# Optimization experiments

Measured on AMD Instinct MI355X. Metric: run time of the kernel, lower is better.

The kernel has to match this reference:

```python
"""Hybrid recurrent decoder trunk: one inference step serving two request groups with shared weights.

Layer pattern (DEPTH layers, sandwich RMSNorm around every sub-layer):
  even layers: one combined input projection -> [HGRN2 heads (A) | RWKV-7 heads (B)] -> concat -> one output projection
  odd layers:  one combined input projection -> [retention heads (C) | RG-LRU channel blocks (D)] -> concat -> one output projection
  every layer: SwiGLU channel mixer
All token mixers are causal recurrences; no softmax attention, so no K/V cache and no page table.

Inputs:
  x_prompt (BATCH, SEQ, D_MODEL)            new sequences, positions 0..SEQ-1
  x_sample (DEC_BATCH, DEC_SEQ, D_MODEL)    new tokens at positions PAST_LEN..PAST_LEN+DEC_SEQ-1
  state_hgrn       (N_EVEN, DEC_BATCH, H_A, DK_A, DV_A)   HGRN2 matrix state
  state_rwkv       (N_EVEN, DEC_BATCH, H_B, N_B, N_B)     RWKV-7 matrix state [value idx, key idx]
  state_rwkv_shift (N_EVEN, DEC_BATCH, D_RWKV_PROJ)       last projected RWKV row (token shift)
  state_ret        (N_ODD, DEC_BATCH, H_C, DK_C, DV_C)    retention matrix state
  state_rglru_conv (N_ODD, DEC_BATCH, CONV_W-1, D_D)      last conv-input rows of the RG-LRU branch
  state_rglru_h    (N_ODD, DEC_BATCH, D_D)                RG-LRU hidden state
  followed by the weights.

Returns the tuple
  (y_prompt (BATCH,SEQ,D_MODEL), y_sample (DEC_BATCH,DEC_SEQ,D_MODEL),
   hgrn_p, hgrn_s, rwkv_p, rwkv_s, shift_p, shift_s, ret_p, ret_s, conv_p, conv_s, h_p, h_s)
where *_p has the layout of the matching state input with leading (layer, BATCH) dims (final states
left by the prompt) and *_s has leading (layer, DEC_BATCH) dims (states after the DEC_SEQ new tokens).
"""
import math
import jax
import jax.numpy as jnp
from jax import lax
import numpy as np

D_MODEL = 2048
BATCH = 4
SEQ = 2048
DEPTH = 4
DEC_BATCH = 128
DEC_SEQ = 8
PAST_LEN = 16384

N_EVEN = (DEPTH + 1) // 2
N_ODD = DEPTH // 2

D_A = D_MODEL // 2
HGRN_EXPAND = 128
H_A = D_A // HGRN_EXPAND
DK_A = HGRN_EXPAND
DV_A = D_A // H_A
D_B = D_MODEL // 2
N_B = 64
H_B = D_B // N_B
R_W = 64
R_A = 64
R_G = 128
D_RWKV_PROJ = 3 * D_B + R_W + R_A + R_G
D_IN_EVEN = 4 * D_A + D_RWKV_PROJ
D_C = D_MODEL // 2
H_C = 4
DK_C = D_C // H_C
DV_C = D_C // H_C
D_D = D_MODEL // 2
H_D = 4
BW_D = D_D // H_D
CONV_W = 4
LRU_C = 8.0
D_IN_ODD = 4 * D_C + 2 * D_D
D_FF = ((8 * D_MODEL + 3 * 256 - 1) // (3 * 256)) * 256

CHUNK = 64
RMS_EPS = 1e-6
GN_EPS = 64e-5
TINY = 1e-30


def rms_norm(x, w, eps=RMS_EPS):
    xf = x.astype(jnp.float32)
    y = xf * lax.rsqrt(jnp.mean(xf * xf, axis=-1, keepdims=True) + eps)
    return (y * w.astype(jnp.float32)).astype(x.dtype)


def split_cols(z, widths):
    idx = np.cumsum(widths)[:-1].tolist()
    return jnp.split(z, idx, axis=-1)


def to_heads(z, nh):
    b, t, _ = z.shape
    return z.reshape(b, t, nh, -1).transpose(0, 2, 1, 3)


def from_heads(o):
    b, h, t, d = o.shape
    return o.transpose(0, 2, 1, 3).reshape(b, t, h * d)


def head_rms(o):
    return o * lax.rsqrt(jnp.mean(o * o, axis=-1, keepdims=True) + RMS_EPS)


def chunked_gated_linear(q, k, v, log_decay, s0):
    '''Chunkwise form of S_t = diag(exp(g_t)) S_{t-1} + k_t v_t^T,  o_t = S_t^T q_t.
    q, k: (B,H,T,dk); v: (B,H,T,dv); log_decay g: (B,H,T,dk) or (B,H,T,1); s0: (B,H,dk,dv).
    Exact per token; chunks only group positions. Returns o (B,H,T,dv) f32 and S_T f32.'''
    bsz, nh, T, _ = q.shape
    dv = v.shape[-1]
    c = math.gcd(T, CHUNK)
    nc = T // c
    f32 = jnp.float32

    def blocks(a):
        a = a.astype(f32).reshape(bsz, nh, nc, c, a.shape[-1])
        return jnp.moveaxis(a, 2, 0)

    causal = jnp.tril(jnp.ones((c, c), dtype=bool))
    scalar_decay = log_decay.shape[-1] == 1

    def step(s, blk):
        qc, kc, vc, gc = blk
        b = jnp.cumsum(gc, axis=2)
        b_last = b[:, :, -1:, :]
        if scalar_decay:
            diff = b[:, :, :, None, 0] - b[:, :, None, :, 0]
            dec = jnp.where(causal, jnp.exp(jnp.where(causal, diff, 0.0)), 0.0)
            att = jnp.einsum('bhtd,bhsd->bhts', qc, kc) * dec
        else:
            diff = b[:, :, :, None, :] - b[:, :, None, :, :]
            cm = causal[:, :, None]
            dec = jnp.where(cm, jnp.exp(jnp.where(cm, diff, 0.0)), 0.0)
            att = jnp.einsum('bhtd,bhsd,bhtsd->bhts', qc, kc, dec)
        o = jnp.einsum('bhts,bhsv->bhtv', att, vc) + jnp.einsum('bhtd,bhdv->bhtv', qc * jnp.exp(b), s)
        s = jnp.exp(b_last[:, :, 0, :, None]) * s + jnp.einsum('bhsd,bhsv->bhdv', kc * jnp.exp(b_last - b), vc)
        return s, o

    s_fin, o = lax.scan(step, s0.astype(f32), (blocks(q), blocks(k), blocks(v), blocks(log_decay)))
    o = jnp.moveaxis(o, 0, 2).reshape(bsz, nh, T, dv)
    return o, s_fin


def rwkv7_scan(r, w, k, v, kk, a, s0):
    '''Per-token RWKV-7 state update S = S diag(w) + (S(-kk)) (kk*a)^T + v k^T, y = S r.
    Inputs (B,T,H,N) f32; s0 (B,H,N,N) indexed [value, key].'''
    xs = tuple(jnp.moveaxis(t, 1, 0) for t in (r, w, k, v, kk, a))

    def step(s, inp):
        r_t, w_t, k_t, v_t, kk_t, a_t = inp
        sa = jnp.einsum('bhij,bhj->bhi', s, -kk_t)
        s = (s * w_t[:, :, None, :] + sa[..., None] * (kk_t * a_t)[:, :, None, :]
             + v_t[..., None] * k_t[:, :, None, :])
        return s, jnp.einsum('bhij,bhj->bhi', s, r_t)

    s_fin, ys = lax.scan(step, s0.astype(jnp.float32), xs)
    return jnp.moveaxis(ys, 0, 1), s_fin


def linear_scan(a, b, h0):
    '''h_t = a_t * h_{t-1} + b_t over axis 1, starting from h0. a, b: (B,T,D).'''
    b = b.at[:, 0].add(a[:, 0] * h0)

    def combine(l, r):
        a_l, b_l = l
        a_r, b_r = r
        return a_l * a_r, a_r * b_l + b_r

    _, h = lax.associative_scan(combine, (a, b), axis=1)
    return h


def hgrn_lower_bounds(lb_raw):
    pr = jax.nn.softmax(lb_raw.astype(jnp.float32), axis=0)
    return jnp.cumsum(pr, axis=0) - pr[0]


def retention_rotary(pos):
    angle = 1.0 / (10000.0 ** jnp.linspace(0.0, 1.0, DK_C // 2, dtype=jnp.float32))
    angle = jnp.repeat(angle, 2)
    ang = pos.astype(jnp.float32)[:, None] * angle[None, :]
    return jnp.sin(ang), jnp.cos(ang)


def theta_shift(x, sin, cos):
    x1 = x[..., ::2]
    x2 = x[..., 1::2]
    rot = jnp.stack((-x2, x1), axis=-1).reshape(x.shape)
    return x * cos[None, :, None, :] + rot * sin[None, :, None, :]


def swiglu(h, w_in, w_out):
    u = jnp.einsum('btd,df->btf', h, w_in)
    gt, up = jnp.split(u, 2, axis=-1)
    return jnp.einsum('btf,fd->btd', jax.nn.silu(gt) * up, w_out)


def even_mixer(h, lb, s_hgrn, s_rwkv, s_shift, p, j):
    f32 = jnp.float32
    bsz, T, _ = h.shape
    z = jnp.einsum('btd,de->bte', h, p['w_in_even'][j])
    z_a, z_b = z[..., :4 * D_A], z[..., 4 * D_A:]
    q, f_logit, i, g = split_cols(z_a, [D_A] * 4)
    zf = f_logit.astype(f32)
    fg = lb + (1.0 - lb) * jax.nn.sigmoid(zf)
    log_f = jnp.log(jnp.maximum(fg, TINY))
    k_a = (1.0 - lb) * jax.nn.sigmoid(-zf)
    o_a, s_hgrn_new = chunked_gated_linear(to_heads(jax.nn.silu(q), H_A), to_heads(k_a, H_A),
                                           to_heads(i, H_A), to_heads(log_f, H_A), s_hgrn)
    o_a = head_rms(o_a) * p['hgrn_norm_w'][j][:, None, :]
    o_a = from_heads(o_a) * jax.nn.silu(g.astype(f32))
    prev = jnp.concatenate([s_shift[:, None, :].astype(z_b.dtype), z_b[:, :-1]], axis=1)
    zs = z_b + (prev - z_b) * p['rwkv_mu'][j]
    shift_new = z_b[:, -1]
    r, kb, v, wl, al, gl = split_cols(zs, [D_B, D_B, D_B, R_W, R_A, R_G])
    w_log = -jnp.exp(-jax.nn.softplus(-(p['rwkv_w0'][j] + jnp.tanh(wl) @ p['rwkv_w2'][j]).astype(f32)) - 0.5)
    decay = jnp.exp(w_log)
    a = jax.nn.sigmoid((p['rwkv_a0'][j] + al @ p['rwkv_a2'][j]).astype(f32))
    gate = (jax.nn.sigmoid(gl) @ p['rwkv_g2'][j]).astype(f32)
    hs = (bsz, T, H_B, N_B)
    r = r.astype(f32).reshape(hs)
    kb = kb.astype(f32).reshape(hs)
    v = v.astype(f32).reshape(hs)
    a = a.reshape(hs)
    decay = decay.reshape(hs)
    kk = kb * p['rwkv_k_k'][j].reshape(H_B, N_B)
    kk = kk / jnp.maximum(jnp.sqrt(jnp.sum(kk * kk, axis=-1, keepdims=True)), 1e-12)
    kb = kb * (1.0 + (a - 1.0) * p['rwkv_k_a'][j].reshape(H_B, N_B))
    y, s_rwkv_new = rwkv7_scan(r, decay, kb, v, kk, a, s_rwkv)
    mean = jnp.mean(y, axis=-1, keepdims=True)
    var = jnp.mean(jnp.square(y - mean), axis=-1, keepdims=True)
    y = ((y - mean) * lax.rsqrt(var + GN_EPS) * p['rwkv_ln_w'][j].reshape(H_B, N_B)
         + p['rwkv_ln_b'][j].reshape(H_B, N_B))
    y = y + jnp.sum(r * kb * p['rwkv_r_k'][j], axis=-1, keepdims=True) * v
    o_b = y.reshape(bsz, T, D_B) * gate
    o = jnp.concatenate([o_a, o_b], axis=-1).astype(h.dtype)
    out = jnp.einsum('bte,ed->btd', o, p['w_out_even'][j])
    return out, s_hgrn_new, s_rwkv_new, shift_new


def odd_mixer(h, pos, s_ret, s_conv, s_h, p, j):
    f32 = jnp.float32
    bsz, T, _ = h.shape
    z = jnp.einsum('btd,de->bte', h, p['w_in_odd'][j])
    q, k, v, g, y_br, x_br = split_cols(z, [D_C] * 4 + [D_D] * 2)
    sin, cos = retention_rotary(pos)
    qh = theta_shift(q.astype(f32).reshape(bsz, T, H_C, DK_C), sin, cos).transpose(0, 2, 1, 3)
    kh = (theta_shift(k.astype(f32).reshape(bsz, T, H_C, DK_C), sin, cos) * DK_C ** -0.5).transpose(0, 2, 1, 3)
    log_gamma = jnp.log1p(-jnp.exp2(-5.0 - jnp.arange(H_C, dtype=f32)))
    lg = jnp.broadcast_to(log_gamma[None, :, None, None], (bsz, H_C, T, 1))
    o_c, s_ret_new = chunked_gated_linear(qh, kh, to_heads(v, H_C), lg, s_ret)
    o_c = from_heads(head_rms(o_c)) * jax.nn.silu(g.astype(f32))
    buf = jnp.concatenate([s_conv.astype(x_br.dtype), x_br], axis=1)
    conv_new = buf[:, -(CONV_W - 1):]
    cw = p['conv_w'][j]
    xc = p['conv_b'][j] + sum(cw[m] * buf[:, m:m + T] for m in range(CONV_W))
    xc = xc.astype(f32)
    xb = xc.reshape(bsz, T, H_D, BW_D)
    rg = jax.nn.sigmoid(jnp.einsum('bthi,hij->bthj', xb, p['rglru_wa'][j]).reshape(bsz, T, D_D) + p['rglru_ba'][j])
    ig = jax.nn.sigmoid(jnp.einsum('bthi,hij->bthj', xb, p['rglru_wx'][j]).reshape(bsz, T, D_D) + p['rglru_bx'][j])
    log_a = -LRU_C * rg * jax.nn.softplus(-p['rglru_lambda'][j].astype(f32))
    a = jnp.exp(log_a)
    mult = jnp.where((pos == 0)[None, :, None], 1.0, jnp.sqrt(-jnp.expm1(2.0 * log_a)))
    hseq = linear_scan(a, mult * ig * xc, s_h.astype(f32))
    h_new = hseq[:, -1]
    o_d = hseq * jax.nn.gelu(y_br.astype(f32), approximate=True)
    o = jnp.concatenate([o_c, o_d], axis=-1).astype(h.dtype)
    out = jnp.einsum('bte,ed->btd', o, p['w_out_odd'][j])
    return out, s_ret_new, conv_new, h_new


def run_trunk(x, pos0, st_hgrn, st_rwkv, st_shift, st_ret, st_conv, st_h, p):
    T = x.shape[1]
    pos = pos0 + jnp.arange(T, dtype=jnp.int32)
    lbs = hgrn_lower_bounds(p['hgrn_lb_raw'])
    n_hgrn, n_rwkv, n_shift, n_ret, n_conv, n_h = [], [], [], [], [], []
    for l in range(DEPTH):
        hn = rms_norm(x, p['norm_mix_pre'][l])
        j = l // 2
        if l % 2 == 0:
            mix, sa, sb, sh = even_mixer(hn, lbs[j], st_hgrn[j], st_rwkv[j], st_shift[j], p, j)
            n_hgrn.append(sa.astype(st_hgrn.dtype))
            n_rwkv.append(sb.astype(st_rwkv.dtype))
            n_shift.append(sh.astype(st_shift.dtype))
        else:
            mix, sc, scv, shh = odd_mixer(hn, pos, st_ret[j], st_conv[j], st_h[j], p, j)
            n_ret.append(sc.astype(st_ret.dtype))
            n_conv.append(scv.astype(st_conv.dtype))
            n_h.append(shh.astype(st_h.dtype))
        x = x + rms_norm(mix, p['norm_mix_post'][l])
        hn = rms_norm(x, p['norm_ffn_pre'][l])
        x = x + rms_norm(swiglu(hn, p['w_ffn_in'][l], p['w_ffn_out'][l]), p['norm_ffn_post'][l])
    return x, (jnp.stack(n_hgrn), jnp.stack(n_rwkv), jnp.stack(n_shift),
               jnp.stack(n_ret), jnp.stack(n_conv), jnp.stack(n_h))


def zero_state(s, batch):
    return jnp.zeros((s.shape[0], batch) + s.shape[2:], s.dtype)


def setup_inputs(seed: int = 0) -> dict:
    key = jax.random.key(seed)
    keys = list(jax.random.split(key, 48))
    f32 = jnp.float32

    def nk():
        return keys.pop()

    def dense(shape, fan_in, s=1.0):
        return jax.random.normal(nk(), shape, f32) * (s * fan_in ** -0.5)

    def gain(shape):
        return 1.0 + 0.05 * jax.random.normal(nk(), shape, f32)

    def small(shape, s=0.02):
        return s * jax.random.normal(nk(), shape, f32)

    u = jax.random.uniform(nk(), (N_ODD, D_D), f32, 0.81, 0.998)
    sl = u ** (1.0 / LRU_C)
    lam = jnp.log(sl) - jnp.log1p(-sl)
    return {
        'x_prompt': jax.random.normal(nk(), (BATCH, SEQ, D_MODEL), f32),
        'x_sample': jax.random.normal(nk(), (DEC_BATCH, DEC_SEQ, D_MODEL), f32),
        'state_hgrn': 0.5 * jax.random.normal(nk(), (N_EVEN, DEC_BATCH, H_A, DK_A, DV_A), f32),
        'state_rwkv': 0.3 * jax.random.normal(nk(), (N_EVEN, DEC_BATCH, H_B, N_B, N_B), f32),
        'state_rwkv_shift': jax.random.normal(nk(), (N_EVEN, DEC_BATCH, D_RWKV_PROJ), f32),
        'state_ret': 0.1 * jax.random.normal(nk(), (N_ODD, DEC_BATCH, H_C, DK_C, DV_C), f32),
        'state_rglru_conv': jax.random.normal(nk(), (N_ODD, DEC_BATCH, CONV_W - 1, D_D), f32),
        'state_rglru_h': 0.5 * jax.random.normal(nk(), (N_ODD, DEC_BATCH, D_D), f32),
        'norm_mix_pre': gain((DEPTH, D_MODEL)),
        'norm_mix_post': gain((DEPTH, D_MODEL)),
        'norm_ffn_pre': gain((DEPTH, D_MODEL)),
        'norm_ffn_post': gain((DEPTH, D_MODEL)),
        'w_in_even': dense((N_EVEN, D_MODEL, D_IN_EVEN), D_MODEL),
        'w_out_even': dense((N_EVEN, D_A + D_B, D_MODEL), D_A + D_B),
        'hgrn_lb_raw': jax.random.normal(nk(), (N_EVEN, D_A), f32),
        'hgrn_norm_w': gain((N_EVEN, H_A, DV_A)),
        'rwkv_mu': jax.random.uniform(nk(), (N_EVEN, D_RWKV_PROJ), f32),
        'rwkv_w0': jax.random.uniform(nk(), (N_EVEN, D_B), f32, -5.0, 1.0),
        'rwkv_w2': dense((N_EVEN, R_W, D_B), R_W, 0.5),
        'rwkv_a0': small((N_EVEN, D_B), 0.1),
        'rwkv_a2': dense((N_EVEN, R_A, D_B), R_A, 0.5),
        'rwkv_g2': dense((N_EVEN, R_G, D_B), R_G),
        'rwkv_k_k': 0.85 + small((N_EVEN, D_B), 0.05),
        'rwkv_k_a': gain((N_EVEN, D_B)),
        'rwkv_r_k': small((N_EVEN, H_B, N_B), 0.1),
        'rwkv_ln_w': gain((N_EVEN, D_B)),
        'rwkv_ln_b': small((N_EVEN, D_B)),
        'w_in_odd': dense((N_ODD, D_MODEL, D_IN_ODD), D_MODEL),
        'w_out_odd': dense((N_ODD, D_C + D_D, D_MODEL), D_C + D_D),
        'conv_w': dense((N_ODD, CONV_W, D_D), CONV_W),
        'conv_b': small((N_ODD, D_D)),
        'rglru_wa': dense((N_ODD, H_D, BW_D, BW_D), BW_D),
        'rglru_ba': small((N_ODD, D_D)),
        'rglru_wx': dense((N_ODD, H_D, BW_D, BW_D), BW_D),
        'rglru_bx': small((N_ODD, D_D)),
        'rglru_lambda': lam,
        'w_ffn_in': dense((DEPTH, D_MODEL, 2 * D_FF), D_MODEL),
        'w_ffn_out': dense((DEPTH, D_FF, D_MODEL), D_FF),
    }


def reference(x_prompt, x_sample, state_hgrn, state_rwkv, state_rwkv_shift, state_ret,
              state_rglru_conv, state_rglru_h, norm_mix_pre, norm_mix_post, norm_ffn_pre,
              norm_ffn_post, w_in_even, w_out_even, hgrn_lb_raw, hgrn_norm_w, rwkv_mu, rwkv_w0,
              rwkv_w2, rwkv_a0, rwkv_a2, rwkv_g2, rwkv_k_k, rwkv_k_a, rwkv_r_k, rwkv_ln_w,
              rwkv_ln_b, w_in_odd, w_out_odd, conv_w, conv_b, rglru_wa, rglru_ba, rglru_wx,
              rglru_bx, rglru_lambda, w_ffn_in, w_ffn_out):
    p = dict(norm_mix_pre=norm_mix_pre, norm_mix_post=norm_mix_post, norm_ffn_pre=norm_ffn_pre,
             norm_ffn_post=norm_ffn_post, w_in_even=w_in_even, w_out_even=w_out_even,
             hgrn_lb_raw=hgrn_lb_raw, hgrn_norm_w=hgrn_norm_w, rwkv_mu=rwkv_mu, rwkv_w0=rwkv_w0,
             rwkv_w2=rwkv_w2, rwkv_a0=rwkv_a0, rwkv_a2=rwkv_a2, rwkv_g2=rwkv_g2,
             rwkv_k_k=rwkv_k_k, rwkv_k_a=rwkv_k_a, rwkv_r_k=rwkv_r_k, rwkv_ln_w=rwkv_ln_w,
             rwkv_ln_b=rwkv_ln_b, w_in_odd=w_in_odd, w_out_odd=w_out_odd, conv_w=conv_w,
             conv_b=conv_b, rglru_wa=rglru_wa, rglru_ba=rglru_ba, rglru_wx=rglru_wx,
             rglru_bx=rglru_bx, rglru_lambda=rglru_lambda, w_ffn_in=w_ffn_in, w_ffn_out=w_ffn_out)
    bp = x_prompt.shape[0]
    y_prompt, st_p = run_trunk(x_prompt, 0,
                               zero_state(state_hgrn, bp), zero_state(state_rwkv, bp),
                               zero_state(state_rwkv_shift, bp), zero_state(state_ret, bp),
                               zero_state(state_rglru_conv, bp), zero_state(state_rglru_h, bp), p)
    y_sample, st_s = run_trunk(x_sample, PAST_LEN, state_hgrn, state_rwkv, state_rwkv_shift,
                               state_ret, state_rglru_conv, state_rglru_h, p)
    hgrn_p, rwkv_p, shift_p, ret_p, conv_p, h_p = st_p
    hgrn_s, rwkv_s, shift_s, ret_s, conv_s, h_s = st_s
    return (y_prompt, y_sample, hgrn_p, hgrn_s, rwkv_p, rwkv_s, shift_p, shift_s,
            ret_p, ret_s, conv_p, conv_s, h_p, h_s)
```

## Files before the change

kernel.hip:

```cpp
#include <hip/hip_runtime.h>
#include <cstdio>
#include <cstdint>
namespace pg8 {
#define PG8_LAS __attribute__((address_space(3)))
typedef unsigned short bf16_t;
typedef short bf16x8 __attribute__((ext_vector_type(8)));
typedef float f32x4 __attribute__((ext_vector_type(4)));
typedef unsigned u32x4 __attribute__((ext_vector_type(4)));
constexpr int BM = 256, BK = 64, HALF = 128, HTB = HALF * BK * 2  , STAGE_BYTES = 8 * HTB, NXCD = 8, WGM = 8;

__host__ __device__ __forceinline__ int lds_byte(int r, int c) { const int st = (r >> 4) * 2 + (c >> 5), rr = r & 15, cc = c & 31, ob = rr * 64 + cc * 2; return st * 1024 + (ob ^ (((ob >> 9) & 1) << 5)); }
__host__ __device__ __forceinline__ void stage_rc(int b, int& R, int& C) { const int st = b / 1024, sb = b % 1024, swz = sb ^ (((sb >> 9) & 1) << 5); R = (st >> 1) * 16 + swz / 64; C = (st & 1) * 32 + (swz % 64) / 2; }
__host__ __device__ __forceinline__ int perm32(int rho) { const int n = rho >> 4, i = rho & 15; return 8 * (i >> 2) + 4 * n + (i & 3); }

struct Unit { int pm, pn; };
struct Gemm { const bf16_t* A; const bf16_t* Bt; int M, N, K, lda, ldb, amask; };

struct StaticOrder {
    int nM, nN, nwg, G, c;
    __host__ __device__ void init(int M, int N, int G_, int c_) { nM = M / BM; nN = N / BM; nwg = nM * nN; G = G_; c = c_; }
    __host__ __device__ bool next(int i, Unit& u) const {
        const long L = (long)i * G + c; if (L >= nwg) return false;
        int wgid = (int)L; { const int q = nwg / NXCD, r = nwg % NXCD, xcd = wgid % NXCD, off = wgid / NXCD; wgid = (xcd < r ? xcd * (q + 1) : r * (q + 1) + (xcd - r) * q) + off; }
        const int nig = WGM * nN, gid = wgid / nig, fm = gid * WGM, gsz = (nM - fm) < WGM ? (nM - fm) : WGM;
        u.pm = fm + ((wgid % nig) % gsz); u.pn = (wgid % nig) / gsz; return true;
    }
    __device__ __forceinline__ void a_ready(const Unit&) const {}
    __device__ __forceinline__ void done(const Unit&) const {}
};

__device__ __forceinline__ unsigned cvt_pk_bf16(float lo, float hi) { unsigned r; asm volatile("v_cvt_pk_bf16_f32 %0, %1, %2" : "=v"(r) : "v"(lo), "v"(hi)); return r; }
typedef float f32x2 __attribute__((ext_vector_type(2)));
template <int ACT  > struct EpiBf16 {
    static constexpr bool PERM = true, AFTER_DRAIN = false; static_assert(ACT == 0, "EpiBf16: ACT is 0");
    bf16_t* O; int ldc; const float* bias; int split_cols; size_t split_stride; float scale0;
    __device__ __forceinline__ void operator()(const f32x4 (&acc)[2][2][4][2], const Unit& u, int wr, int wc, int fr, int fq) const {
        const int row0 = u.pm * BM + wr * 64 + fr; int colt = u.pn * BM; bf16_t* base = O;
        float sc = 1.f; if (split_cols) { const int t = colt / split_cols; base += (size_t)t * split_stride; colt -= t * split_cols; if (t == 0) sc = scale0; }
        const int col0 = colt + wc * 32 + 8 * fq, bcol0 = u.pn * BM + wc * 32 + 8 * fq;
        f32x4 bv[2][2];
#pragma unroll
        for (int bj = 0; bj < 2; ++bj)
#pragma unroll
            for (int n = 0; n < 2; ++n) bv[bj][n] = bias ? *(const f32x4*)(bias + bcol0 + bj * HALF + 4 * n) : (f32x4){0.f, 0.f, 0.f, 0.f};
#pragma unroll
        for (int ai = 0; ai < 2; ++ai)
#pragma unroll
            for (int m = 0; m < 4; ++m) { bf16_t* rowp = base + (size_t)(row0 + ai * HALF + m * 16) * ldc + col0;
#pragma unroll
                for (int bj = 0; bj < 2; ++bj) { f32x4 v0 = acc[ai][bj][m][0] + bv[bj][0], v1 = acc[ai][bj][m][1] + bv[bj][1];

                    v0 = v0 * sc; v1 = v1 * sc; u32x4 w; w.x = cvt_pk_bf16(v0[0], v0[1]); w.y = cvt_pk_bf16(v0[2], v0[3]); w.z = cvt_pk_bf16(v1[0], v1[1]); w.w = cvt_pk_bf16(v1[2], v1[3]);
                    *(u32x4*)(rowp + bj * HALF) = w; } }
    }
};


struct EpiF32 {
    static constexpr bool PERM = false, AFTER_DRAIN = false;
    float* C; int ldc; const float* bias;
    __device__ __forceinline__ void operator()(const f32x4 (&acc)[2][2][4][2], const Unit& u, int wr, int wc, int fr, int fq) const {
        const int row0 = u.pm * BM + wr * 64 + fr, col0 = u.pn * BM + wc * 32 + 4 * fq;
        f32x4 bv[2][2];
#pragma unroll
        for (int bj = 0; bj < 2; ++bj)
#pragma unroll
            for (int n = 0; n < 2; ++n) bv[bj][n] = bias ? *(const f32x4*)(bias + col0 + bj * HALF + n * 16) : (f32x4){0.f, 0.f, 0.f, 0.f};
#pragma unroll
        for (int ai = 0; ai < 2; ++ai)
#pragma unroll
            for (int m = 0; m < 4; ++m) { float* rowp = C + (size_t)(row0 + ai * HALF + m * 16) * ldc + col0;
#pragma unroll
                for (int bj = 0; bj < 2; ++bj)
#pragma unroll
                    for (int n = 0; n < 2; ++n) *(f32x4*)(rowp + bj * HALF + n * 16) = acc[ai][bj][m][n] + bv[bj][n]; }
    }
};
struct EpiSwiGLU {
    static constexpr bool PERM = true, AFTER_DRAIN = false;
    bf16_t* O; int ldc;
    __device__ __forceinline__ static float sw(float g, float u) { return g * u * __builtin_amdgcn_rcpf(1.0f + __builtin_amdgcn_exp2f(-1.44269504f * g)); }
    __device__ __forceinline__ void operator()(const f32x4 (&acc)[2][2][4][2], const Unit& u, int wr, int wc, int fr, int fq) const {
        const int row0 = u.pm * BM + wr * 64 + fr, col0 = u.pn * HALF + wc * 32 + 8 * fq;
#pragma unroll
        for (int ai = 0; ai < 2; ++ai)
#pragma unroll
            for (int m = 0; m < 4; ++m) { bf16_t* rowp = O + (size_t)(row0 + ai * HALF + m * 16) * ldc + col0;
                const f32x4 g0 = acc[ai][0][m][0], g1 = acc[ai][0][m][1], u0 = acc[ai][1][m][0], u1 = acc[ai][1][m][1];
                u32x4 w; w.x = cvt_pk_bf16(sw(g0[0], u0[0]), sw(g0[1], u0[1])); w.y = cvt_pk_bf16(sw(g0[2], u0[2]), sw(g0[3], u0[3]));
                w.z = cvt_pk_bf16(sw(g1[0], u1[0]), sw(g1[1], u1[1])); w.w = cvt_pk_bf16(sw(g1[2], u1[2]), sw(g1[3], u1[3]));
                *(u32x4*)rowp = w; }
    }
};
template <class Epi, class Sched, bool ALIGN_EPI = false, bool SP2 = false>
__device__ __forceinline__ void gemm_phase(PG8_LAS unsigned char* lds, const Gemm g, const Sched& S, const Epi& E) {
    int tid_ = threadIdx.x; asm volatile("" : "+v"(tid_)); const int tid = tid_, wid = __builtin_amdgcn_readfirstlane(tid >> 6), lane = tid & 63, wr = wid >> 2, wc = wid & 3, fr = lane & 15, fq = lane >> 4;
    const int K = g.K, nt = K / BK;
    unsigned voffA[2], voffB[2];
#pragma unroll
    for (int i = 0; i < 2; ++i) { int R, C; stage_rc(tid * 16 + i * 8192, R, C); const int Rb = Epi::PERM ? ((R & ~31) + perm32(R & 31)) : R;
        voffA[i] = (unsigned)(R * g.lda + C) * 2u; voffB[i] = (unsigned)(Rb * g.ldb + C) * 2u; }
    const size_t kstep = (size_t)(BK * 2);
    const size_t hstepA = (size_t)HALF * g.lda * 2, hstepB = (size_t)HALF * g.ldb * 2;
    const size_t tstepA = 2 * hstepA, tstepB = 2 * hstepB;
    const unsigned ldsw = (unsigned)wid * 1024u;
    const int aoff = lds_byte(wr * 64 + fr, fq * 8), boff = lds_byte(wc * 32 + fr, fq * 8);
#define PG8_SA(b, h) (((b) * 2 + (h)) * HTB)
#define PG8_SB(b, h) ((4 + (b) * 2 + (h)) * HTB)
#define PG8_STAGE(bufoff, gbase, voff) do { _Pragma("unroll") for (int _i = 0; _i < 2; ++_i) \
        __builtin_amdgcn_global_load_lds((const unsigned*)((const char*)(gbase) + (voff)[_i]), (PG8_LAS unsigned*)(lds + (bufoff) + ldsw + _i * 8192), 16, 0, 0); } while (0)
#define PG8_LDA(dst, b, h) do { _Pragma("unroll") for (int m = 0; m < 4; ++m) _Pragma("unroll") for (int k = 0; k < 2; ++k) dst[m][k] = *(const PG8_LAS bf16x8*)(lds + PG8_SA(b, h) + aoff + m * 2048 + k * 1024); } while (0)
#define PG8_LDB(dst, b, h) do { _Pragma("unroll") for (int n = 0; n < 2; ++n) _Pragma("unroll") for (int k = 0; k < 2; ++k) dst[n][k] = *(const PG8_LAS bf16x8*)(lds + PG8_SB(b, h) + boff + n * 2048 + k * 1024); } while (0)
#define PG8_MMA(ai, bj, At, Bt) do { __builtin_amdgcn_s_setprio(1); _Pragma("unroll") for (int m = 0; m < 4; ++m) _Pragma("unroll") for (int n = 0; n < 2; ++n) _Pragma("unroll") for (int k = 0; k < 2; ++k) \
        acc[ai][bj][m][n] = __builtin_amdgcn_mfma_f32_16x16x32_bf16(Bt[n][k], At[m][k], acc[ai][bj][m][n], 0, 0, 0); __builtin_amdgcn_s_setprio(0); } while (0)
#define PG8_WAIT_V(n) asm volatile("s_waitcnt vmcnt(" #n ")" ::: "memory")
#define PG8_WAIT_L(n) asm volatile("s_waitcnt lgkmcnt(" #n ")" ::: "memory")
#define PG8_BAR __builtin_amdgcn_s_barrier()
#define PG8_SCHED __builtin_amdgcn_sched_barrier(0)
    Unit cur, nxt; int ui = 0;
    if (!S.next(0, cur)) return;
    f32x4 acc[2][2][4][2];
#pragma unroll
    for (int a = 0; a < 2; ++a)
#pragma unroll
        for (int b = 0; b < 2; ++b)
#pragma unroll
            for (int m = 0; m < 4; ++m)
#pragma unroll
                for (int n = 0; n < 2; ++n) acc[a][b][m][n] = (f32x4){0.f, 0.f, 0.f, 0.f};
    bf16x8 At[4][2], B0[2][2], B1[2][2];
    const char* cA = (const char*)g.A + (size_t)cur.pm * tstepA + (size_t)((cur.pn & g.amask) * 512); const char* cB = (const char*)g.Bt + (size_t)cur.pn * tstepB;
    S.a_ready(cur);
    if constexpr (SP2) {
        PG8_STAGE(PG8_SB(0, 0), cB, voffB); PG8_STAGE(PG8_SB(0, 1), cB + hstepB, voffB); PG8_STAGE(PG8_SA(0, 0), cA, voffA); PG8_STAGE(PG8_SA(0, 1), cA + hstepA, voffA);
        if (wr == 1) PG8_BAR;
        PG8_WAIT_V(2); PG8_BAR;
        PG8_STAGE(PG8_SB(1, 0), cB + kstep, voffB); PG8_STAGE(PG8_SA(1, 0), cA + kstep, voffA); PG8_STAGE(PG8_SB(1, 1), cB + hstepB + kstep, voffB);
        PG8_WAIT_V(6); PG8_BAR;
    } else {
        PG8_STAGE(PG8_SB(0, 0), cB, voffB); PG8_STAGE(PG8_SA(0, 0), cA, voffA); PG8_STAGE(PG8_SB(0, 1), cB + hstepB, voffB); PG8_STAGE(PG8_SA(0, 1), cA + hstepA, voffA);
        if (wr == 1) PG8_BAR;
        PG8_WAIT_V(4); PG8_BAR;
        PG8_STAGE(PG8_SB(1, 0), cB + kstep, voffB); PG8_STAGE(PG8_SA(1, 0), cA + kstep, voffA); PG8_STAGE(PG8_SB(1, 1), cB + hstepB + kstep, voffB);
        PG8_WAIT_V(6); PG8_BAR;
    }
    for (;;) {
        const bool has_next = S.next(ui + 1, nxt);
        const char* nA = has_next ? (const char*)g.A + (size_t)nxt.pm * tstepA + (size_t)((nxt.pn & g.amask) * 512) : cA; const char* nB = has_next ? (const char*)g.Bt + (size_t)nxt.pn * tstepB : cB;
        for (int t = 0; t < nt; t += 2) {
            const bool last = (t == nt - 2);
            const char* a1 = cA + (size_t)(t + 1) * kstep;
            const char* a2 = last ? nA : cA + (size_t)(t + 2) * kstep; const char* b2 = last ? nB : cB + (size_t)(t + 2) * kstep;
            const char* a3 = a2 + kstep; const char* b3 = b2 + kstep;
            if (last && has_next) S.a_ready(nxt);
            if constexpr (SP2) {
            PG8_LDB(B0, 0, 0); PG8_LDB(B1, 0, 1); PG8_SCHED; PG8_LDA(At, 0, 0); PG8_STAGE(PG8_SA(1, 1), a1 + hstepA, voffA);
            PG8_WAIT_V(8); PG8_WAIT_L(0); PG8_BAR; PG8_MMA(0, 0, At, B0); PG8_MMA(0, 1, At, B1); PG8_BAR; PG8_SCHED;
            PG8_LDA(At, 0, 1); PG8_STAGE(PG8_SB(0, 0), b2, voffB); PG8_STAGE(PG8_SB(0, 1), b2 + hstepB, voffB); PG8_STAGE(PG8_SA(0, 0), a2, voffA);
            PG8_WAIT_V(8); PG8_WAIT_L(0); PG8_BAR; PG8_MMA(1, 0, At, B0); PG8_MMA(1, 1, At, B1); PG8_BAR; PG8_SCHED;
            PG8_LDB(B0, 1, 0); PG8_LDB(B1, 1, 1); PG8_SCHED; PG8_LDA(At, 1, 0); PG8_STAGE(PG8_SA(0, 1), a2 + hstepA, voffA);
            PG8_WAIT_V(8); PG8_WAIT_L(0); PG8_BAR; PG8_MMA(0, 0, At, B0); PG8_MMA(0, 1, At, B1); PG8_BAR; PG8_SCHED;
            PG8_LDA(At, 1, 1); PG8_STAGE(PG8_SB(1, 0), b3, voffB); PG8_STAGE(PG8_SB(1, 1), b3 + hstepB, voffB); PG8_STAGE(PG8_SA(1, 0), a3, voffA);
            PG8_WAIT_V(8); PG8_WAIT_L(0); PG8_BAR; PG8_MMA(1, 0, At, B0); PG8_MMA(1, 1, At, B1); PG8_BAR; PG8_SCHED;
            } else {
            PG8_LDB(B0, 0, 0); PG8_SCHED; PG8_LDA(At, 0, 0); PG8_STAGE(PG8_SA(1, 1), a1 + hstepA, voffA);
            PG8_WAIT_L(8); PG8_BAR; PG8_WAIT_L(0); PG8_MMA(0, 0, At, B0); PG8_BAR; PG8_SCHED;
            PG8_LDB(B1, 0, 1); PG8_STAGE(PG8_SB(0, 0), b2, voffB);
            PG8_BAR; PG8_WAIT_L(0); PG8_MMA(0, 1, At, B1); PG8_BAR;
            PG8_LDA(At, 0, 1); PG8_STAGE(PG8_SA(0, 0), a2, voffA);
            PG8_BAR; PG8_WAIT_L(0); PG8_MMA(1, 0, At, B0); PG8_BAR; PG8_SCHED;
            PG8_STAGE(PG8_SB(0, 1), b2 + hstepB, voffB);
            PG8_WAIT_V(6); PG8_BAR; PG8_MMA(1, 1, At, B1); PG8_BAR;
            PG8_LDB(B0, 1, 0); PG8_SCHED; PG8_LDA(At, 1, 0); PG8_STAGE(PG8_SA(0, 1), a2 + hstepA, voffA);
            PG8_WAIT_L(8); PG8_BAR; PG8_WAIT_L(0); PG8_MMA(0, 0, At, B0); PG8_BAR; PG8_SCHED;
            PG8_LDB(B1, 1, 1); PG8_STAGE(PG8_SB(1, 0), b3, voffB);
            PG8_BAR; PG8_WAIT_L(0); PG8_MMA(0, 1, At, B1); PG8_BAR;
            PG8_LDA(At, 1, 1); PG8_STAGE(PG8_SA(1, 0), a3, voffA);
            PG8_BAR; PG8_WAIT_L(0); PG8_MMA(1, 0, At, B0); PG8_BAR; PG8_SCHED;
            PG8_STAGE(PG8_SB(1, 1), b3 + hstepB, voffB);
            PG8_WAIT_V(6); PG8_BAR; PG8_MMA(1, 1, At, B1); PG8_BAR;
            }
        }
        if constexpr (ALIGN_EPI) { if (wr == 0) PG8_BAR; }
        if constexpr (!Epi::AFTER_DRAIN) { E(acc, cur, wr, wc, fr, fq); S.done(cur); }
        if (!has_next) break;
#pragma unroll
        for (int a = 0; a < 2; ++a)
#pragma unroll
            for (int b = 0; b < 2; ++b)
#pragma unroll
                for (int m = 0; m < 4; ++m)
#pragma unroll
                    for (int n = 0; n < 2; ++n) acc[a][b][m][n] = (f32x4){0.f, 0.f, 0.f, 0.f};
        cur = nxt; cA = nA; cB = nB; ++ui;
        if constexpr (ALIGN_EPI) { if (wr == 1) PG8_BAR; }
    }
    PG8_WAIT_V(0);
    if constexpr (!ALIGN_EPI) { if (wr == 0) PG8_BAR; }
    PG8_BAR;
    if constexpr (Epi::AFTER_DRAIN) { E.fused(acc, cur, wr, wc, fr, fq, lds, wid, lane); S.done(cur); }
#undef PG8_SA
#undef PG8_SB
#undef PG8_STAGE
#undef PG8_LDA
#undef PG8_LDB
#undef PG8_MMA
#undef PG8_WAIT_V
#undef PG8_WAIT_L
#undef PG8_BAR
#undef PG8_SCHED
}
}

constexpr int DM = 2048, NPB = 4, SEQ = 2048, NDB = 128, DSEQ = 8;
constexpr int MP = NPB * SEQ, MS = NDB * DSEQ, M = MP + MS, NSEQ = NPB + NDB;
constexpr int DINE = 7424, DINO = 6144, DRP = 3328, DFF = 5632;
constexpr float RMS_EPS = 1e-6f, GN_EPS = 64e-5f;
constexpr int NWAVES = 8, NTHR = 512;

constexpr size_t SZ_HGRN = 8 * 128 * 128, SZ_RWKV = 16 * 64 * 64, SZ_RET = 4 * 256 * 256, SZ_CONV = 3 * 1024;
constexpr size_t O_HGRN_P = (size_t)M * DM;
constexpr size_t O_HGRN_S = O_HGRN_P + 2 * NPB * SZ_HGRN;
constexpr size_t O_RWKV_P = O_HGRN_S + 2 * NDB * SZ_HGRN;
constexpr size_t O_RWKV_S = O_RWKV_P + 2 * NPB * SZ_RWKV;
constexpr size_t O_SHIFT_P = O_RWKV_S + 2 * NDB * SZ_RWKV;
constexpr size_t O_SHIFT_S = O_SHIFT_P + 2 * NPB * DRP;
constexpr size_t O_RET_P = O_SHIFT_S + 2 * NDB * DRP;
constexpr size_t O_RET_S = O_RET_P + 2 * NPB * SZ_RET;
constexpr size_t O_CONV_P = O_RET_S + 2 * NDB * SZ_RET;
constexpr size_t O_CONV_S = O_CONV_P + 2 * NPB * SZ_CONV;
constexpr size_t O_H_P = O_CONV_S + 2 * NDB * SZ_CONV;
constexpr size_t O_H_S = O_H_P + 2 * NPB * 1024;
constexpr size_t O_END = O_H_S + 2 * NDB * 1024;
static_assert(O_END == 141944832ull, "output size");

constexpr size_t WS_CTL = 0, CTL_BYTES = 1u << 20;
constexpr size_t WS_WIE = CTL_BYTES;
constexpr size_t WS_WOE = WS_WIE + 2ull * DINE * DM * 2;
constexpr size_t WS_WIO = WS_WOE + 2ull * DM * DM * 2;
constexpr size_t WS_WOO = WS_WIO + 2ull * DINO * DM * 2;
constexpr size_t WS_WFI = WS_WOO + 2ull * DM * DM * 2;
constexpr size_t WS_WFO = WS_WFI + 4ull * 2 * DFF * DM * 2;
constexpr size_t WS_WLR = WS_WFO + 4ull * DM * DFF * 2;
constexpr size_t WS_WGT = WS_WLR + 2ull * 3072 * 256 * 2;
constexpr size_t WS_BLR = WS_WGT + 2ull * 2048 * 256 * 2;
constexpr size_t WS_BGT = WS_BLR + 2ull * 3072 * 4;
constexpr size_t WS_ROT = WS_BGT + 2ull * 2048 * 4;
constexpr size_t WS_HN = WS_ROT + 2056ull * 128 * 8;
constexpr size_t WS_Z = WS_HN + (size_t)M * DM * 2;
constexpr size_t WS_O = WS_Z + (size_t)M * DINE * 2;
constexpr size_t WS_MIX = WS_O + (size_t)M * DM * 2;
constexpr size_t WS_ACT = WS_MIX + (size_t)M * DM * 4;
constexpr size_t WS_SA = WS_ACT + (size_t)M * DFF * 2;
constexpr size_t WS_SG = WS_SA + (size_t)M * 1024 * 2;
constexpr size_t WS_ORAW = WS_SG + (size_t)M * 3072 * 4;
constexpr size_t WS_YRAW = WS_ORAW + (size_t)M * 1024 * 4;
constexpr size_t WS_RK = WS_YRAW + (size_t)M * 1024 * 4;
constexpr size_t WS_END = WS_RK + (size_t)M * 16 * 4;
static_assert(WS_HN % 256 == 0 && WS_Z % 256 == 0 && WS_SG % 256 == 0, "alignment");
constexpr int CW_BAR = 4096;

constexpr int RING_OFF = 0, RING_BYTES = 131072;
constexpr int LDSCTL_OFF = RING_BYTES, MISC_OFF = LDSCTL_OFF + 320;
constexpr int LDS_BYTES = 147456;

#define GAS __attribute__((address_space(1)))
#define LAS __attribute__((address_space(3)))
typedef unsigned short bf16;
typedef unsigned v4u __attribute__((ext_vector_type(4)));
typedef unsigned v2u __attribute__((ext_vector_type(2)));
typedef float f32x4 __attribute__((ext_vector_type(4)));
typedef float f32x2 __attribute__((ext_vector_type(2)));
#define LDS_WAIT() asm volatile("s_waitcnt lgkmcnt(0)" ::: "memory")
__device__ __forceinline__ unsigned f2bf(float f) { unsigned u = __builtin_bit_cast(unsigned, f); return (u + 0x7fffu + ((u >> 16) & 1u)) >> 16; }
__device__ __forceinline__ unsigned pk2(float lo, float hi) { return f2bf(lo) | (f2bf(hi) << 16); }
__device__ __forceinline__ float bf2f(bf16 b) { return __uint_as_float((unsigned)b << 16); }
__device__ __forceinline__ float bflo(unsigned w) { return __uint_as_float(w << 16); }
__device__ __forceinline__ float bfhi(unsigned w) { return __uint_as_float(w & 0xffff0000u); }
__device__ __forceinline__ void unpack8(const v4u w, float (&f)[8]) { f[0] = bflo(w.x); f[1] = bfhi(w.x); f[2] = bflo(w.y); f[3] = bfhi(w.y); f[4] = bflo(w.z); f[5] = bfhi(w.z); f[6] = bflo(w.w); f[7] = bfhi(w.w); }
__device__ __forceinline__ v4u pack8(const float (&f)[8]) { v4u w; w.x = pk2(f[0], f[1]); w.y = pk2(f[2], f[3]); w.z = pk2(f[4], f[5]); w.w = pk2(f[6], f[7]); return w; }
__device__ __forceinline__ float sigm(float x) { return 1.0f / (1.0f + __expf(-x)); }
__device__ __forceinline__ float siluf(float x) { return x * sigm(x); }
template <int CTRL> __device__ __forceinline__ float dpp(float x) { return __builtin_bit_cast(float, __builtin_amdgcn_update_dpp(0, __builtin_bit_cast(int, x), CTRL, 0xF, 0xF, true)); }
__device__ __forceinline__ float quad_sum(float x) { x += dpp<0xB1>(x); x += dpp<0x4E>(x); return x; }
__device__ __forceinline__ float oct_sum(float x) { x = quad_sum(x); x += dpp<0x141>(x); return x; }
__device__ __forceinline__ float row16_sum(float x) { x = oct_sum(x); x += dpp<0x140>(x); return x; }
__device__ __forceinline__ float wave_sum(float v) {
#pragma unroll
    for (int o = 1; o < 64; o <<= 1) v += __shfl_xor(v, o);
    return v;
}
__device__ __forceinline__ int seq_T(int s) { return s < NPB ? SEQ : DSEQ; }
__device__ __forceinline__ int seq_row0(int s) { return s < NPB ? s * SEQ : MP + (s - NPB) * DSEQ; }
__device__ __forceinline__ void row_ts(int row, int& t, int& s) { if (row < MP) { t = row & (SEQ - 1); s = row >> 11; } else { const int r2 = row - MP; t = r2 & (DSEQ - 1); s = NPB + (r2 >> 3); } }
__device__ __forceinline__ float* st_out_ptr(float* out, size_t base_p, size_t base_s, size_t per, int j, int s) {
    return s < NPB ? out + base_p + ((size_t)j * NPB + s) * per : out + base_s + ((size_t)j * NDB + (s - NPB)) * per; }

#define XB_TMO      128
#define XB_XCNT(j)  (256  + 64 * (j))
#define XB_XSUB(j)  (1280 + 64 * (j))
#define XB_XGEN(j)  (2304 + 64 * (j))
#define XB_TOP      3328
#define XB_TOPGEN   3392
#define XCD_BAR_WORDS 3456
#define XB_SPIN_CAP (1u << 18)

__device__ __forceinline__ unsigned xb_ld(unsigned* p)              { return __hip_atomic_load(p, __ATOMIC_RELAXED, __HIP_MEMORY_SCOPE_AGENT); }
__device__ __forceinline__ unsigned xb_add(unsigned* p, unsigned v) { return __hip_atomic_fetch_add(p, v, __ATOMIC_RELAXED, __HIP_MEMORY_SCOPE_AGENT); }
__device__ __forceinline__ unsigned xb_xcc_id() { return (unsigned)__builtin_amdgcn_s_getreg((3 << 11) | 20) & 0xFu; }
#define XB_SPIN(cond, bar) do { unsigned _sp = 0; while (cond) { __builtin_amdgcn_s_sleep(1); \
    if ((++_sp & 255u) == 0u) { if (xb_ld(&(bar)[XB_TMO])) break; if (_sp > XB_SPIN_CAP) { atomicAdd(&(bar)[XB_TMO], 1u); break; } } } } while (0)

struct XcdBarrier {
    unsigned* bar; unsigned x;
    volatile LAS unsigned* st;
};

__device__ __forceinline__ XcdBarrier xcd_barrier_post(unsigned* bar, volatile LAS unsigned* st) {
    XcdBarrier b; b.bar = bar; b.x = xb_xcc_id(); b.st = st;
    if (threadIdx.x == 0) (void)xb_add(&bar[XB_XCNT(b.x)], 1u);
    return b;
}
__device__ __forceinline__ void xcd_barrier_complete(unsigned* bar, unsigned x, unsigned& nloc, unsigned& nx) {
    const unsigned G = gridDim.x * gridDim.y * gridDim.z;
    unsigned sum, cnt, mine, sp = 0u;
    for (;;) {
        sum = 0u; cnt = 0u; mine = 0u;
#pragma unroll
        for (unsigned j = 0; j < 16; ++j) { const unsigned c = xb_ld(&bar[XB_XCNT(j)]); sum += c; cnt += (c > 0u) ? 1u : 0u; mine = (j == x) ? c : mine; }
        if (sum == G) break;
        __builtin_amdgcn_s_sleep(1);
        if ((++sp & 255u) == 0u) { if (xb_ld(&bar[XB_TMO])) break; if (sp > XB_SPIN_CAP) { atomicAdd(&bar[XB_TMO], 1u); break; } }
    }
    nloc = mine > 0u ? mine : 1u; nx = cnt > 0u ? cnt : 1u;
}

__device__ __forceinline__ void xcd_barrier(const XcdBarrier& b) {
    asm volatile("s_waitcnt vmcnt(0)" ::: "memory");
    __syncthreads();
    if (threadIdx.x == 0) {
        unsigned* bar = b.bar;
        __builtin_amdgcn_s_waitcnt(0);
        unsigned nloc = b.st[0], nx = b.st[1];
        if (nloc == 0u) { xcd_barrier_complete(bar, b.x, nloc, nx); b.st[0] = nloc; b.st[1] = nx; }
        const unsigned old = xb_add(&bar[XB_XSUB(b.x)], 1u);
        const unsigned gen = old / nloc;
        if (old + 1u == (gen + 1u) * nloc) {
            __builtin_amdgcn_fence(__ATOMIC_RELEASE, "agent");
            asm volatile("s_waitcnt vmcnt(0)" ::: "memory");
            const unsigned og = xb_add(&bar[XB_TOP], 1u);
            const unsigned tg = og / nx;
            if (og + 1u == (tg + 1u) * nx) xb_add(&bar[XB_TOPGEN], 1u);
            else XB_SPIN(xb_ld(&bar[XB_TOPGEN]) == tg, bar);
            __builtin_amdgcn_fence(__ATOMIC_ACQUIRE, "agent");
            xb_add(&bar[XB_XGEN(b.x)], 1u);
            asm volatile("s_waitcnt vmcnt(0)" ::: "memory");
        } else {
            XB_SPIN(xb_ld(&bar[XB_XGEN(b.x)]) == gen, bar);
            __builtin_amdgcn_fence(__ATOMIC_ACQUIRE, "agent");
            asm volatile("s_waitcnt vmcnt(0)" ::: "memory");
        }
    }
    __syncthreads();
}


__device__ __forceinline__ void p0_transpose_item(const float* W, int K, int N, bf16* WT, int mode, LAS unsigned char* scr, int item, int lane) {
    const int nblk = N / 64, kb = item / nblk, nb = item - kb * nblk, k0 = 64 * kb, n0 = 64 * nb;
    const GAS float* src = (const GAS float*)W + (size_t)(k0 + (lane >> 4) * 16) * N + n0 + (lane & 15) * 4;
    f32x4 v[16];
#pragma unroll
    for (int i = 0; i < 16; ++i) v[i] = *(const GAS f32x4*)(src + (size_t)i * N);
#pragma unroll
    for (int e = 0; e < 4; ++e) {
        v4u a, b; a.x = pk2(v[0][e], v[1][e]); a.y = pk2(v[2][e], v[3][e]); a.z = pk2(v[4][e], v[5][e]); a.w = pk2(v[6][e], v[7][e]);
        b.x = pk2(v[8][e], v[9][e]); b.y = pk2(v[10][e], v[11][e]); b.z = pk2(v[12][e], v[13][e]); b.w = pk2(v[14][e], v[15][e]);
        LAS unsigned char* p = scr + ((lane & 15) * 4 + e) * 144 + (lane >> 4) * 32;
        *(LAS v4u*)p = a; *(LAS v4u*)(p + 16) = b;
    }
    LDS_WAIT();
    int nrow0 = n0;
    if (mode == 1) { const int up = n0 >= DFF ? 1 : 0, c = n0 - up * DFF; nrow0 = (c >> 7) * 256 + (c & 127) + up * 128; }
#pragma unroll
    for (int jj = 0; jj < 8; ++jj) { const int n = (lane >> 3) + 8 * jj;
        const v4u o = *(const LAS v4u*)(scr + n * 144 + (lane & 7) * 16);
        *(GAS v4u*)((GAS bf16*)WT + (size_t)(nrow0 + n) * K + k0 + (lane & 7) * 8) = o; }
    LDS_WAIT();
}

template <bool HAS_MIX, bool HAS_HN>
__device__ __forceinline__ void norm_row(const float* xin, const float* mix, float* xout, const float* wpost, const float* wpre, bf16* hn, int lane) {
    const GAS f32x4* xr = (const GAS f32x4*)xin + lane;
    f32x4 x[8];
#pragma unroll
    for (int jj = 0; jj < 8; ++jj) x[jj] = xr[64 * jj];
    if (HAS_MIX) {
        const GAS f32x4* mr = (const GAS f32x4*)mix + lane; const GAS f32x4* wp = (const GAS f32x4*)wpost + lane;
        f32x4 m[8]; float s = 0.f;
#pragma unroll
        for (int jj = 0; jj < 8; ++jj) { m[jj] = mr[64 * jj]; s += (m[jj].x * m[jj].x + m[jj].y * m[jj].y) + (m[jj].z * m[jj].z + m[jj].w * m[jj].w); }
        const float rs = rsqrtf(wave_sum(s) * (1.0f / DM) + RMS_EPS);
#pragma unroll
        for (int jj = 0; jj < 8; ++jj) { const f32x4 w = wp[64 * jj]; x[jj] = x[jj] + m[jj] * rs * w; }
    }
    GAS f32x4* xo = (GAS f32x4*)xout + lane;
#pragma unroll
    for (int jj = 0; jj < 8; ++jj) xo[64 * jj] = x[jj];
    if (HAS_HN) {
        float s = 0.f;
#pragma unroll
        for (int jj = 0; jj < 8; ++jj) s += (x[jj].x * x[jj].x + x[jj].y * x[jj].y) + (x[jj].z * x[jj].z + x[jj].w * x[jj].w);
        const float rs = rsqrtf(wave_sum(s) * (1.0f / DM) + RMS_EPS);
        const GAS f32x4* wq = (const GAS f32x4*)wpre + lane; GAS v2u* ho = (GAS v2u*)hn + lane;
#pragma unroll
        for (int jj = 0; jj < 8; ++jj) { const f32x4 w = wq[64 * jj]; const f32x4 y = x[jj] * rs * w; v2u o; o.x = pk2(y.x, y.y); o.y = pk2(y.z, y.w); ho[64 * jj] = o; }
    }
}

template <int VPL>
__device__ __forceinline__ void hgrn_unit(LAS float* L, const bf16* Z, int j, int s, int h, int vs, const float* st_in, float* st_out, float* ORAW, const float* lbraw, int tid) {
    constexpr int TB = VPL == 1 ? 32 : 8, NV = 16 * VPL;
    LAS float* Q = L; LAS float* K = Q + TB * 128; LAS float* F = K + TB * 128; LAS float* V = F + TB * 128; LAS float* OP = V + TB * NV;
    const int T = seq_T(s), row0 = seq_row0(s);
    const int w = tid >> 6, lane = tid & 63, vl = lane >> 2, dl = lane & 3, dk0 = 16 * w + 4 * dl;
    const int vcol0 = vs * NV + vl * VPL;
    float S[VPL][4];
#pragma unroll
    for (int c = 0; c < VPL; ++c)
#pragma unroll
        for (int e = 0; e < 4; ++e) S[c][e] = st_in ? st_in[(size_t)(dk0 + e) * 128 + vcol0 + c] : 0.f;
    const int ptt = tid >> 4, pd8 = (tid & 15) * 8;
    float lb[8];
#pragma unroll
    for (int e = 0; e < 8; ++e) lb[e] = (j == 0) ? 0.f : sigm(lbraw[1024 + h * 128 + pd8 + e] - lbraw[h * 128 + pd8 + e]);
    for (int t0 = 0; t0 < T; t0 += TB) {
        __syncthreads();
        if (ptt < TB) {
            const bf16* zr = Z + (size_t)(row0 + t0 + ptt) * DINE + h * 128 + pd8;
            float zq[8], zf[8]; unpack8(*(const GAS v4u*)zr, zq); unpack8(*(const GAS v4u*)(zr + 1024), zf);
            float q[8], k[8], f[8];
#pragma unroll
            for (int e = 0; e < 8; ++e) { q[e] = siluf(zq[e]); const float ex = __expf(-zf[e]); const float sg = 1.0f / (1.0f + ex); f[e] = lb[e] + (1.0f - lb[e]) * sg; k[e] = (1.0f - lb[e]) * (ex < 1e30f ? ex * sg : 1.0f); }
            LAS f32x4* qd = (LAS f32x4*)(Q + ptt * 128 + pd8); LAS f32x4* kd = (LAS f32x4*)(K + ptt * 128 + pd8); LAS f32x4* fd = (LAS f32x4*)(F + ptt * 128 + pd8);
            qd[0] = (f32x4){q[0], q[1], q[2], q[3]}; qd[1] = (f32x4){q[4], q[5], q[6], q[7]};
            kd[0] = (f32x4){k[0], k[1], k[2], k[3]}; kd[1] = (f32x4){k[4], k[5], k[6], k[7]};
            fd[0] = (f32x4){f[0], f[1], f[2], f[3]}; fd[1] = (f32x4){f[4], f[5], f[6], f[7]};
        }
        for (int idx = tid; idx < TB * NV; idx += NTHR) { const int tt = idx / NV, c = idx - tt * NV; V[idx] = bf2f(Z[(size_t)(row0 + t0 + tt) * DINE + 2048 + h * 128 + vs * NV + c]); }
        __syncthreads();
#pragma unroll 2
        for (int tt = 0; tt < TB; ++tt) {
            const f32x4 q4 = *(const LAS f32x4*)(Q + tt * 128 + dk0), k4 = *(const LAS f32x4*)(K + tt * 128 + dk0), f4 = *(const LAS f32x4*)(F + tt * 128 + dk0);
#pragma unroll
            for (int c = 0; c < VPL; ++c) {
                const float v = V[tt * NV + vl * VPL + c]; float o = 0.f;
#pragma unroll
                for (int e = 0; e < 4; ++e) { S[c][e] = f4[e] * S[c][e] + k4[e] * v; o += S[c][e] * q4[e]; }
                o = quad_sum(o);
                if (dl == 0) OP[(w * TB + tt) * NV + vl * VPL + c] = o;
            }
        }
        __syncthreads();
        for (int idx = tid; idx < TB * NV; idx += NTHR) { const int tt = idx / NV, c = idx - tt * NV; float o = 0.f;
#pragma unroll
            for (int ww = 0; ww < 8; ++ww) o += OP[(ww * TB + tt) * NV + c];
            ORAW[(size_t)(row0 + t0 + tt) * 1024 + h * 128 + vs * NV + c] = o; }
    }
#pragma unroll
    for (int c = 0; c < VPL; ++c)
#pragma unroll
        for (int e = 0; e < 4; ++e) st_out[(size_t)(dk0 + e) * 128 + vcol0 + c] = S[c][e];
}

struct RwkvP { const float *mu, *kk, *ka, *rk; };
template <int RPL>
__device__ __forceinline__ void rwkv_unit(LAS float* L, const bf16* Z, const float* SG, const RwkvP P, int s, int h, int rbase, bool write_rk, const float* st_shift, const float* st_in, float* st_out, float* YRAW, float* RK, int tid) {
    constexpr int TB = RPL == 1 ? 32 : 8, NR = 16 * RPL;
    LAS float* Wd = L; LAS float* KK = Wd + TB * 64; LAS float* KA = KK + TB * 64; LAS float* KB = KA + TB * 64; LAS float* R = KB + TB * 64; LAS float* Vv = R + TB * 64; LAS float* Yo = Vv + TB * NR;
    const int T = seq_T(s), row0 = seq_row0(s);
    const int w = tid >> 6, lane = tid & 63, il = tid >> 4, jp = tid & 15;
    float S[RPL][4];
    if (tid < 256) {
#pragma unroll
        for (int rr = 0; rr < RPL; ++rr) { f32x4 v = (f32x4){0.f, 0.f, 0.f, 0.f}; if (st_in) v = *(const GAS f32x4*)(st_in + (size_t)(rbase + il + 16 * rr) * 64 + 4 * jp);
            S[rr][0] = v.x; S[rr][1] = v.y; S[rr][2] = v.z; S[rr][3] = v.w; }
    }
    const int colr = h * 64 + lane;
    const float mu_r = P.mu[colr], mu_k = P.mu[1024 + colr], mu_v = P.mu[2048 + colr], c_kk = P.kk[colr], c_ka = P.ka[colr], c_rk = P.rk[colr];
    for (int t0 = 0; t0 < T; t0 += TB) {
        __syncthreads();
        for (int tt = w; tt < TB; tt += 8) {
            const int t = t0 + tt, row = row0 + t;
            const bf16* zb = Z + (size_t)row * DINE + 4096 + colr;
            const float r0 = bf2f(zb[0]), k0 = bf2f(zb[1024]), v0 = bf2f(zb[2048]);
            float pr = 0.f, pk = 0.f, pv = 0.f;
            if (t > 0) { pr = bf2f(zb[-DINE]); pk = bf2f(zb[1024 - DINE]); pv = bf2f(zb[2048 - DINE]); }
            else if (st_shift) { pr = st_shift[colr]; pk = st_shift[1024 + colr]; pv = st_shift[2048 + colr]; }
            const float r = r0 + (pr - r0) * mu_r, kb = k0 + (pk - k0) * mu_k, v = v0 + (pv - v0) * mu_v;
            const float wpre = SG[(size_t)row * 3072 + colr], apre = SG[(size_t)row * 3072 + 1024 + colr];
            const float wdec = __expf(-0.6065306597f * sigm(wpre)), a = sigm(apre);
            float kk = kb * c_kk; const float n2 = wave_sum(kk * kk); kk = kk / fmaxf(sqrtf(n2), 1e-12f);
            const float kbm = kb * (1.0f + (a - 1.0f) * c_ka);
            const float rk = wave_sum(r * kbm * c_rk);
            Wd[tt * 64 + lane] = wdec; KK[tt * 64 + lane] = kk; KA[tt * 64 + lane] = kk * a; KB[tt * 64 + lane] = kbm; R[tt * 64 + lane] = r;
            if (lane >= rbase && lane < rbase + NR) Vv[tt * NR + lane - rbase] = v;
            if (write_rk && lane == 0) RK[(size_t)row * 16 + h] = rk;
        }
        __syncthreads();
        if (tid < 256) {
#pragma unroll 2
            for (int tt = 0; tt < TB; ++tt) {
                const f32x4 w4 = *(const LAS f32x4*)(Wd + tt * 64 + 4 * jp), kk4 = *(const LAS f32x4*)(KK + tt * 64 + 4 * jp), ka4 = *(const LAS f32x4*)(KA + tt * 64 + 4 * jp),
                            kb4 = *(const LAS f32x4*)(KB + tt * 64 + 4 * jp), r4 = *(const LAS f32x4*)(R + tt * 64 + 4 * jp);
#pragma unroll
                for (int rr = 0; rr < RPL; ++rr) {
                    const float v = Vv[tt * NR + il + 16 * rr];
                    float sa = (S[rr][0] * kk4.x + S[rr][1] * kk4.y) + (S[rr][2] * kk4.z + S[rr][3] * kk4.w);
                    sa = -row16_sum(sa);
                    S[rr][0] = S[rr][0] * w4.x + (sa * ka4.x + v * kb4.x); S[rr][1] = S[rr][1] * w4.y + (sa * ka4.y + v * kb4.y);
                    S[rr][2] = S[rr][2] * w4.z + (sa * ka4.z + v * kb4.z); S[rr][3] = S[rr][3] * w4.w + (sa * ka4.w + v * kb4.w);
                    float y = (S[rr][0] * r4.x + S[rr][1] * r4.y) + (S[rr][2] * r4.z + S[rr][3] * r4.w);
                    y = row16_sum(y);
                    if (jp == 0) Yo[tt * NR + il + 16 * rr] = y;
                }
            }
        }
        __syncthreads();
        for (int idx = tid; idx < TB * NR; idx += NTHR) { const int tt = idx / NR, i = idx - tt * NR; YRAW[(size_t)(row0 + t0 + tt) * 1024 + h * 64 + rbase + i] = Yo[idx]; }
    }
    if (tid < 256) {
#pragma unroll
        for (int rr = 0; rr < RPL; ++rr) *(GAS f32x4*)(st_out + (size_t)(rbase + il + 16 * rr) * 64 + 4 * jp) = (f32x4){S[rr][0], S[rr][1], S[rr][2], S[rr][3]};
    }
}

template <int VPL>
__device__ __forceinline__ void ret_unit(LAS float* L, const bf16* Z, const f32x2* ROT, int s, int h, int vs, const float* st_in, float* st_out, float* ORAW, int tid) {
    constexpr int TB = VPL == 1 ? 32 : 8, NV = 16 * VPL;
    LAS float* Q = L; LAS float* K = Q + TB * 256; LAS float* V = K + TB * 256; LAS float* OP = V + TB * NV;
    const int T = seq_T(s), row0 = seq_row0(s), pbase = s < NPB ? 0 : 2048;
    const int w = tid >> 6, lane = tid & 63, vl = lane >> 2, dl = lane & 3, dk0 = 32 * w + 8 * dl;
    const int vcol0 = vs * NV + vl * VPL;
    const float gamma = 1.0f - exp2f(-5.0f - (float)h);
    float S[VPL][8];
#pragma unroll
    for (int c = 0; c < VPL; ++c)
#pragma unroll
        for (int e = 0; e < 8; ++e) S[c][e] = st_in ? st_in[(size_t)(dk0 + e) * 256 + vcol0 + c] : 0.f;
    for (int t0 = 0; t0 < T; t0 += TB) {
        __syncthreads();
        for (int idx = tid; idx < TB * 128; idx += NTHR) {
            const int tt = idx >> 7, pi = idx & 127; const size_t zo = (size_t)(row0 + t0 + tt) * DINO + h * 256 + 2 * pi;
            const f32x2 sc = ROT[(size_t)(pbase + t0 + tt) * 128 + pi];
            const unsigned qw = *(const GAS unsigned*)(Z + zo), kw = *(const GAS unsigned*)(Z + zo + 1024);
            const float q1 = bflo(qw), q2 = bfhi(qw), k1 = bflo(kw) * 0.0625f, k2 = bfhi(kw) * 0.0625f;
            *(LAS f32x2*)(Q + tt * 256 + 2 * pi) = (f32x2){q1 * sc.y - q2 * sc.x, q2 * sc.y + q1 * sc.x};
            *(LAS f32x2*)(K + tt * 256 + 2 * pi) = (f32x2){k1 * sc.y - k2 * sc.x, k2 * sc.y + k1 * sc.x};
        }
        for (int idx = tid; idx < TB * NV; idx += NTHR) { const int tt = idx / NV, c = idx - tt * NV; V[idx] = bf2f(Z[(size_t)(row0 + t0 + tt) * DINO + 2048 + h * 256 + vs * NV + c]); }
        __syncthreads();
#pragma unroll 2
        for (int tt = 0; tt < TB; ++tt) {
            const f32x4 qa = *(const LAS f32x4*)(Q + tt * 256 + dk0), qb = *(const LAS f32x4*)(Q + tt * 256 + dk0 + 4), ka = *(const LAS f32x4*)(K + tt * 256 + dk0), kb = *(const LAS f32x4*)(K + tt * 256 + dk0 + 4);
            const float q8[8] = {qa.x, qa.y, qa.z, qa.w, qb.x, qb.y, qb.z, qb.w}, k8[8] = {ka.x, ka.y, ka.z, ka.w, kb.x, kb.y, kb.z, kb.w};
#pragma unroll
            for (int c = 0; c < VPL; ++c) {
                const float v = V[tt * NV + vl * VPL + c]; float o = 0.f;
#pragma unroll
                for (int e = 0; e < 8; ++e) { S[c][e] = gamma * S[c][e] + k8[e] * v; o += S[c][e] * q8[e]; }
                o = quad_sum(o);
                if (dl == 0) OP[(w * TB + tt) * NV + vl * VPL + c] = o;
            }
        }
        __syncthreads();
        for (int idx = tid; idx < TB * NV; idx += NTHR) { const int tt = idx / NV, c = idx - tt * NV; float o = 0.f;
#pragma unroll
            for (int ww = 0; ww < 8; ++ww) o += OP[(ww * TB + tt) * NV + c];
            ORAW[(size_t)(row0 + t0 + tt) * 1024 + h * 256 + vs * NV + c] = o; }
    }
#pragma unroll
    for (int c = 0; c < VPL; ++c)
#pragma unroll
        for (int e = 0; e < 8; ++e) st_out[(size_t)(dk0 + e) * 256 + vcol0 + c] = S[c][e];
}

struct LruP { const float *cw, *cb, *lam; };
template <bool WRITE>
__device__ __forceinline__ f32x2 rglru_seg(const bf16* Z, const float* SG, bf16* O, const LruP P, int s, int ch, int tb, int n, float h0, const float* st_conv) {
    const int row0 = seq_row0(s); const bool prompt = s < NPB;
    const float lam_sp = log1pf(__expf(-P.lam[ch]));
    const float cw0 = P.cw[ch], cw1 = P.cw[1024 + ch], cw2 = P.cw[2048 + ch], cw3 = P.cw[3072 + ch], cb = P.cb[ch];
    float x3, x2, x1;
    {
        float tap[3];
#pragma unroll
        for (int m = 0; m < 3; ++m) { const int tm = tb - 3 + m;
            tap[m] = tm >= 0 ? bf2f(Z[(size_t)(row0 + tm) * DINO + 5120 + ch]) : (st_conv ? st_conv[(size_t)(3 + tm) * 1024 + ch] : 0.f); }
        x3 = tap[0]; x2 = tap[1]; x1 = tap[2];
    }
    float hh = h0, A = 1.0f;
    for (int t = tb; t < tb + n; ++t) {
        const size_t row = (size_t)(row0 + t);
        const float x0 = bf2f(Z[row * DINO + 5120 + ch]);
        const float xc = cb + ((cw0 * x3 + cw1 * x2) + (cw2 * x1 + cw3 * x0));
        const float rg = sigm(SG[row * 2048 + ch]), ig = sigm(SG[row * 2048 + 1024 + ch]);
        const float a = __expf(-8.0f * rg * lam_sp);
        const float mult = (prompt && t == 0) ? 1.0f : sqrtf(fmaxf(1.0f - a * a, 0.f));
        hh = a * hh + mult * ig * xc; A *= a;
        if (WRITE) { const float y = bf2f(Z[row * DINO + 4096 + ch]); const float u = 0.7978845608f * (y + 0.044715f * y * y * y);
            O[row * 2048 + 1024 + ch] = (bf16)f2bf(hh * y * sigm(2.0f * u)); }
        x3 = x2; x2 = x1; x1 = x0;
    }
    return (f32x2){A, hh};
}

#define CAS __attribute__((address_space(4)))
struct Args { const float* in[38]; float* out; unsigned char* ws; int ph_lo, ph_hi; };
__device__ __forceinline__ int opaque_tid() { int t = threadIdx.x; asm volatile("" : "+v"(t)); return t; }
__device__ __forceinline__ const CAS Args* opaque_args() { size_t z = 0; asm volatile("" : "+s"(z)); return (const CAS Args*)((const CAS char*)__builtin_amdgcn_kernarg_segment_ptr() + z); }
#ifndef MK_ONE_LAUNCH
#define MK_ONE_LAUNCH 1
#endif
#ifndef DIS_P0
#define DIS_P0 0
#endif
#ifndef DIS_A
#define DIS_A 0
#endif
#ifndef DIS_B
#define DIS_B 0
#endif
#ifndef DIS_C
#define DIS_C 0
#endif
#ifndef DIS_D
#define DIS_D 0
#endif
#ifndef DIS_E
#define DIS_E 0
#endif
#ifndef DIS_A2
#define DIS_A2 0
#endif
#ifndef DIS_F
#define DIS_F 0
#endif
#ifndef DIS_G
#define DIS_G 0
#endif
constexpr int N_PHASES = 39;

__global__ void __launch_bounds__(NTHR, 2) mega_fwd(Args args) {
    extern __shared__ __attribute__((aligned(16))) unsigned char lds_raw[];
    LAS unsigned char* lds = (LAS unsigned char*)lds_raw;
    volatile LAS unsigned* MISC = (volatile LAS unsigned*)(lds + MISC_OFF);
    const int G = gridDim.x, bx = blockIdx.x;
    for (int u = threadIdx.x; u < (LDS_BYTES - LDSCTL_OFF) / 4; u += NTHR) ((LAS unsigned*)(lds + LDSCTL_OFF))[u] = 0u;
    __syncthreads();
#if MK_ONE_LAUNCH
    XcdBarrier bar = xcd_barrier_post((unsigned*)(args.ws + WS_CTL) + CW_BAR, MISC + 8);
#define GRID_BAR() xcd_barrier(bar)
#else
#define GRID_BAR() do { } while (0)
#endif
    const int lo = args.ph_lo, hi = args.ph_hi;
    int ph = 0;
#define IN_PH (lo <= ph && ph < hi)
#define END_PH do { if (IN_PH && (ph + 1) < hi) GRID_BAR(); ++ph; } while (0)

#define PHASE_ENV \
    const int tid = opaque_tid(); const int lane = tid & 63, wave = __builtin_amdgcn_readfirstlane(tid >> 6); \
    const int gw = bx * NWAVES + wave, NGW = G * NWAVES, gt = bx * NTHR + tid, NGT = G * NTHR; (void)gw; (void)NGW; (void)gt; (void)NGT; (void)lane; \
    const CAS Args* ap = opaque_args(); unsigned char* ws = ap->ws; float* out = ap->out; (void)out; \
    bf16* HN = (bf16*)(ws + WS_HN); bf16* Z = (bf16*)(ws + WS_Z); bf16* OB = (bf16*)(ws + WS_O); float* MIX = (float*)(ws + WS_MIX); bf16* ACT = (bf16*)(ws + WS_ACT); \
    bf16* SA = (bf16*)(ws + WS_SA); float* SG = (float*)(ws + WS_SG); float* ORAW = (float*)(ws + WS_ORAW); float* YRAW = (float*)(ws + WS_YRAW); float* RKB = (float*)(ws + WS_RK); \
    const f32x2* ROT = (const f32x2*)(ws + WS_ROT); (void)HN; (void)Z; (void)OB; (void)MIX; (void)ACT; (void)SA; (void)SG; (void)ORAW; (void)YRAW; (void)RKB; (void)ROT;
#define AIN(k) (ap->in[k])

    if (IN_PH && !DIS_P0) { PHASE_ENV
        LAS unsigned char* scr = lds + RING_OFF + wave * 9216;
        constexpr int I_IE = (DM / 64) * (DINE / 64), I_OE = (DM / 64) * (DM / 64), I_IO = (DM / 64) * (DINO / 64), I_FI = (DM / 64) * (2 * DFF / 64), I_FO = (DFF / 64) * (DM / 64);
        constexpr int NITEMS = 2 * I_IE + 2 * I_OE + 2 * I_IO + 2 * I_OE + 4 * I_FI + 4 * I_FO;
        for (int it = gw; it < NITEMS; it += NGW) {
            int r = it;
            if (r < 2 * I_IE) { const int l = r / I_IE; p0_transpose_item(AIN(12) + (size_t)l * DM * DINE, DM, DINE, (bf16*)(ws + WS_WIE) + (size_t)l * DINE * DM, 0, scr, r - l * I_IE, lane); continue; } r -= 2 * I_IE;
            if (r < 2 * I_OE) { const int l = r / I_OE; p0_transpose_item(AIN(13) + (size_t)l * DM * DM, DM, DM, (bf16*)(ws + WS_WOE) + (size_t)l * DM * DM, 0, scr, r - l * I_OE, lane); continue; } r -= 2 * I_OE;
            if (r < 2 * I_IO) { const int l = r / I_IO; p0_transpose_item(AIN(27) + (size_t)l * DM * DINO, DM, DINO, (bf16*)(ws + WS_WIO) + (size_t)l * DINO * DM, 0, scr, r - l * I_IO, lane); continue; } r -= 2 * I_IO;
            if (r < 2 * I_OE) { const int l = r / I_OE; p0_transpose_item(AIN(28) + (size_t)l * DM * DM, DM, DM, (bf16*)(ws + WS_WOO) + (size_t)l * DM * DM, 0, scr, r - l * I_OE, lane); continue; } r -= 2 * I_OE;
            if (r < 4 * I_FI) { const int l = r / I_FI; p0_transpose_item(AIN(36) + (size_t)l * DM * 2 * DFF, DM, 2 * DFF, (bf16*)(ws + WS_WFI) + (size_t)l * 2 * DFF * DM, 1, scr, r - l * I_FI, lane); continue; } r -= 4 * I_FI;
            { const int l = r / I_FO; p0_transpose_item(AIN(37) + (size_t)l * DFF * DM, DFF, DM, (bf16*)(ws + WS_WFO) + (size_t)l * DM * DFF, 0, scr, r - l * I_FO, lane); }
        }
        for (int idx = gt; idx < 2 * 3072 * 256; idx += NGT) { const int jj = idx / (3072 * 256), r = idx - jj * 3072 * 256, n = r >> 8, k = r & 255; float v = 0.f;
            if (n < 1024) { if (k < 64) v = AIN(18)[((size_t)jj * 64 + k) * 1024 + n]; }
            else if (n < 2048) { if (k >= 64 && k < 128) v = AIN(20)[((size_t)jj * 64 + (k - 64)) * 1024 + (n - 1024)]; }
            else { if (k >= 128) v = AIN(21)[((size_t)jj * 128 + (k - 128)) * 1024 + (n - 2048)]; }
            ((bf16*)(ws + WS_WLR))[idx] = (bf16)f2bf(v); }
        for (int idx = gt; idx < 2 * 3072; idx += NGT) { const int jj = idx / 3072, n = idx - jj * 3072;
            ((float*)(ws + WS_BLR))[idx] = n < 1024 ? AIN(17)[jj * 1024 + n] : (n < 2048 ? AIN(19)[jj * 1024 + n - 1024] : 0.f); }
        for (int idx = gt; idx < 2 * 2048 * 256; idx += NGT) { const int jj = idx / (2048 * 256), r = idx - jj * 2048 * 256, n = r >> 8, k = r & 255, n2 = n & 1023, hd = n2 >> 8, jc = n2 & 255;
            const float* src = n < 1024 ? AIN(31) : AIN(33);
            ((bf16*)(ws + WS_WGT))[idx] = (bf16)f2bf(src[(((size_t)jj * 4 + hd) * 256 + k) * 256 + jc]); }
        for (int idx = gt; idx < 2 * 2048; idx += NGT) { const int jj = idx / 2048, n = idx - jj * 2048;
            ((float*)(ws + WS_BGT))[idx] = n < 1024 ? AIN(32)[jj * 1024 + n] : AIN(34)[jj * 1024 + n - 1024]; }
        for (int idx = gt; idx < 2056 * 128; idx += NGT) { const int pi = idx >> 7, i = idx & 127; const double pos = pi < 2048 ? (double)pi : (double)(16384 + pi - 2048);
            const double ang = pos * exp(-9.210340371976184 * ((double)i / 127.0));
            ((f32x2*)(ws + WS_ROT))[idx] = (f32x2){(float)sin(ang), (float)cos(ang)}; }
        for (int row = gw; row < M; row += NGW) {
            const float* xin = row < MP ? AIN(0) + (size_t)row * DM : AIN(1) + (size_t)(row - MP) * DM;
            norm_row<false, true>(xin, nullptr, out + (size_t)row * DM, nullptr, AIN(8), HN + (size_t)row * DM, lane);
        }
    }
    END_PH;

    for (int hl = 0; hl < 8; ++hl) {
        const int l = hl >> 1, j = l >> 1; const bool mixer = (hl & 1) == 0, even = (l & 1) == 0;
        if (mixer) {
            if (IN_PH && !DIS_A) { PHASE_ENV
                const int N = even ? DINE : DINO;
                const bf16* Bt = even ? (const bf16*)(ws + WS_WIE) + (size_t)j * DINE * DM : (const bf16*)(ws + WS_WIO) + (size_t)j * DINO * DM;
                pg8::Gemm g{HN, Bt, M, N, DM, DM, DM, 0}; pg8::StaticOrder S; S.init(M, N, G, bx);
                pg8::EpiBf16<0> E{Z, N, nullptr, 0, 0, 1.f};
                pg8::gemm_phase<pg8::EpiBf16<0>, pg8::StaticOrder, true, true>(lds + RING_OFF, g, S, E);
            }
            END_PH;
            if (IN_PH && !DIS_B) { PHASE_ENV
                LAS float* L = (LAS float*)(lds + RING_OFF);
                if (even) {
                    const float* mu = AIN(16) + (size_t)j * DRP; const float* st_shift = AIN(4) + (size_t)j * NDB * DRP;
                    for (int idx = gt; idx < M * 32; idx += NGT) {
                        const int row = idx >> 5, c8 = idx & 31; int t, s; row_ts(row, t, s);
                        const bf16* zr = Z + (size_t)row * DINE + 7168 + c8 * 8;
                        float c[8], p[8]; unpack8(*(const GAS v4u*)zr, c);
                        if (t > 0) unpack8(*(const GAS v4u*)(zr - DINE), p);
                        else {
#pragma unroll
                            for (int e = 0; e < 8; ++e) p[e] = s >= NPB ? st_shift[(size_t)(s - NPB) * DRP + 3072 + c8 * 8 + e] : 0.f; }
                        float o[8];
#pragma unroll
                        for (int e = 0; e < 8; ++e) { const float zs = c[e] + (p[e] - c[e]) * mu[3072 + c8 * 8 + e];
                            o[e] = c8 < 8 ? 2.0f * sigm(2.0f * zs) - 1.0f : (c8 < 16 ? zs : sigm(zs)); }
                        *(GAS v4u*)(SA + (size_t)row * 256 + c8 * 8) = pack8(o);
                    }
                    for (int idx = gt; idx < NSEQ * DRP; idx += NGT) { const int s = idx / DRP, c = idx - s * DRP;
                        st_out_ptr(out, O_SHIFT_P, O_SHIFT_S, DRP, j, s)[c] = bf2f(Z[(size_t)(seq_row0(s) + seq_T(s) - 1) * DINE + 4096 + c]); }
                    const float* lbraw = AIN(14);
                    for (int u = bx; u < 256 + 1024; u += G) {
                        if (u < 256) { const int s = u >> 6, h = (u >> 3) & 7, vs = u & 7;
                            hgrn_unit<1>(L, Z, j, s, h, vs, nullptr, st_out_ptr(out, O_HGRN_P, O_HGRN_S, SZ_HGRN, j, s) + (size_t)h * 16384, ORAW, lbraw, tid); }
                        else { const int u2 = u - 256, b = u2 >> 3, h = u2 & 7, s = NPB + b;
                            hgrn_unit<8>(L, Z, j, s, h, 0, AIN(2) + ((size_t)j * NDB + b) * SZ_HGRN + (size_t)h * 16384, st_out_ptr(out, O_HGRN_P, O_HGRN_S, SZ_HGRN, j, s) + (size_t)h * 16384, ORAW, lbraw, tid); }
                    }
                } else {
                    const float* cw = AIN(29) + (size_t)j * 4 * 1024; const float* cb = AIN(30) + (size_t)j * 1024; const float* st_conv = AIN(6) + (size_t)j * NDB * SZ_CONV;
                    for (int idx = gt; idx < M * 128; idx += NGT) {
                        const int row = idx >> 7, c8 = idx & 127, c0 = c8 * 8; int t, s; row_ts(row, t, s);
                        float acc[8];
#pragma unroll
                        for (int e = 0; e < 8; ++e) acc[e] = cb[c0 + e];
#pragma unroll
                        for (int m = 0; m < 4; ++m) { const int tm = t - 3 + m; float x[8];
                            if (tm >= 0) unpack8(*(const GAS v4u*)(Z + (size_t)(row - 3 + m) * DINO + 5120 + c0), x);
                            else {
#pragma unroll
                                for (int e = 0; e < 8; ++e) x[e] = s >= NPB ? st_conv[(size_t)(s - NPB) * SZ_CONV + (size_t)(3 + tm) * 1024 + c0 + e] : 0.f; }
#pragma unroll
                            for (int e = 0; e < 8; ++e) acc[e] += cw[m * 1024 + c0 + e] * x[e]; }
                        *(GAS v4u*)(SA + (size_t)row * 1024 + c0) = pack8(acc);
                    }
                    for (int idx = gt; idx < NSEQ * 3 * 1024; idx += NGT) { const int s = idx / 3072, r = (idx - s * 3072) >> 10, c = idx & 1023;
                        st_out_ptr(out, O_CONV_P, O_CONV_S, SZ_CONV, j, s)[r * 1024 + c] = bf2f(Z[(size_t)(seq_row0(s) + seq_T(s) - 3 + r) * DINO + 5120 + c]); }
                    for (int u = bx; u < 256 + 1024; u += G) {
                        if (u < 256) { const int s = u >> 6, h = (u >> 4) & 3, vs = u & 15;
                            ret_unit<1>(L, Z, ROT, s, h, vs, nullptr, st_out_ptr(out, O_RET_P, O_RET_S, SZ_RET, j, s) + (size_t)h * 65536, ORAW, tid); }
                        else { const int u2 = u - 256, b = u2 >> 3, h = (u2 >> 1) & 3, vs = u2 & 1, s = NPB + b;
                            ret_unit<8>(L, Z, ROT, s, h, vs, AIN(5) + ((size_t)j * NDB + b) * SZ_RET + (size_t)h * 65536, st_out_ptr(out, O_RET_P, O_RET_S, SZ_RET, j, s) + (size_t)h * 65536, ORAW, tid); }
                    }
                }
            }
            END_PH;
            if (IN_PH && !DIS_C) { PHASE_ENV
                const int N = even ? 3072 : 2048;
                const bf16* Bt = even ? (const bf16*)(ws + WS_WLR) + (size_t)j * 3072 * 256 : (const bf16*)(ws + WS_WGT) + (size_t)j * 2048 * 256;
                const float* bias = even ? (const float*)(ws + WS_BLR) + j * 3072 : (const float*)(ws + WS_BGT) + j * 2048;
                pg8::Gemm g{SA, Bt, M, N, 256, even ? 256 : 1024, 256, even ? 0 : 3}; pg8::StaticOrder S; S.init(M, N, G, bx);
                pg8::EpiF32 E{SG, N, bias};
                pg8::gemm_phase<pg8::EpiF32, pg8::StaticOrder, true, true>(lds + RING_OFF, g, S, E);
            }
            END_PH;
            if (IN_PH && !DIS_D) { PHASE_ENV
                LAS float* L = (LAS float*)(lds + RING_OFF);
                if (even) {
                    const RwkvP P{AIN(16) + (size_t)j * DRP, AIN(22) + (size_t)j * 1024, AIN(23) + (size_t)j * 1024, AIN(24) + (size_t)j * 1024};
                    for (int u = bx; u < 256 + 2048; u += G) {
                        if (u < 256) { const int s = u >> 6, h = (u >> 2) & 15, sl = u & 3;
                            rwkv_unit<1>(L, Z, SG, P, s, h, sl * 16, sl == 0, nullptr, nullptr, st_out_ptr(out, O_RWKV_P, O_RWKV_S, SZ_RWKV, j, s) + (size_t)h * 4096, YRAW, RKB, tid); }
                        else { const int u2 = u - 256, b = u2 >> 4, h = u2 & 15, s = NPB + b;
                            rwkv_unit<4>(L, Z, SG, P, s, h, 0, true, AIN(4) + ((size_t)j * NDB + b) * DRP, AIN(3) + ((size_t)j * NDB + b) * SZ_RWKV + (size_t)h * 4096,
                                         st_out_ptr(out, O_RWKV_P, O_RWKV_S, SZ_RWKV, j, s) + (size_t)h * 4096, YRAW, RKB, tid); }
                    }
                } else {
                    for (int row = gw; row < M; row += NGW) {
                        const GAS f32x4* orow = (const GAS f32x4*)(ORAW + (size_t)row * 1024 + 16 * lane);
                        float o[16];
#pragma unroll
                        for (int q = 0; q < 4; ++q) { const f32x4 v = orow[q]; o[4 * q] = v.x; o[4 * q + 1] = v.y; o[4 * q + 2] = v.z; o[4 * q + 3] = v.w; }
                        float ss = 0.f;
#pragma unroll
                        for (int e = 0; e < 16; ++e) ss += o[e] * o[e];
                        const float rs = rsqrtf(row16_sum(ss) * (1.0f / 256.0f) + RMS_EPS);
                        float g[16]; { float t8[8]; unpack8(*(const GAS v4u*)(Z + (size_t)row * DINO + 3072 + 16 * lane), t8);
#pragma unroll
                            for (int e = 0; e < 8; ++e) g[e] = t8[e];
                            unpack8(*(const GAS v4u*)(Z + (size_t)row * DINO + 3072 + 16 * lane + 8), t8);
#pragma unroll
                            for (int e = 0; e < 8; ++e) g[8 + e] = t8[e]; }
                        float r0[8], r1[8];
#pragma unroll
                        for (int e = 0; e < 8; ++e) { r0[e] = o[e] * rs * siluf(g[e]); r1[e] = o[8 + e] * rs * siluf(g[8 + e]); }
                        *(GAS v4u*)(OB + (size_t)row * DM + 16 * lane) = pack8(r0); *(GAS v4u*)(OB + (size_t)row * DM + 16 * lane + 8) = pack8(r1);
                    }
                    const LruP P{AIN(29) + (size_t)j * 4 * 1024, AIN(30) + (size_t)j * 1024, AIN(35) + (size_t)j * 1024};
                    for (int u = bx; u < 256; u += G) {
                        const int s = u >> 6, cg = u & 63, cl = tid & 15, ch = cg * 16 + cl, chunk = tid >> 4;
                        __syncthreads();
                        const f32x2 ah = rglru_seg<false>(Z, SG, OB, P, s, ch, chunk * 64, 64, 0.f, nullptr);
                        L[chunk * 16 + cl] = ah.x; L[512 + chunk * 16 + cl] = ah.y;
                        __syncthreads();
                        float hin = 0.f;
                        for (int c2 = 0; c2 < chunk; ++c2) hin = L[c2 * 16 + cl] * hin + L[512 + c2 * 16 + cl];
                        const f32x2 r = rglru_seg<true>(Z, SG, OB, P, s, ch, chunk * 64, 64, hin, nullptr);
                        if (chunk == 31) st_out_ptr(out, O_H_P, O_H_S, 1024, j, s)[ch] = r.y;
                    }
                    for (int idx = gt; idx < NDB * 1024; idx += NGT) { const int b = idx >> 10, ch = idx & 1023, s = NPB + b;
                        const f32x2 r = rglru_seg<true>(Z, SG, OB, P, s, ch, 0, DSEQ, AIN(7)[((size_t)j * NDB + b) * 1024 + ch], AIN(6) + ((size_t)j * NDB + b) * SZ_CONV);
                        st_out_ptr(out, O_H_P, O_H_S, 1024, j, s)[ch] = r.y; }
                }
            }
            END_PH;
            if (even) {
                if (IN_PH && !DIS_E) { PHASE_ENV
                    const float* nw = AIN(15) + (size_t)j * 1024; const float* lnw = AIN(25) + (size_t)j * 1024; const float* lnb = AIN(26) + (size_t)j * 1024;
                    const float* mu = AIN(16) + (size_t)j * DRP + 2048; const float* st_shift = AIN(4) + (size_t)j * NDB * DRP;
                    for (int row = gw; row < M; row += NGW) {
                        int t, s; row_ts(row, t, s);
                        const int c0 = 16 * lane;
                        {
                            const GAS f32x4* orow = (const GAS f32x4*)(ORAW + (size_t)row * 1024 + c0);
                            float o[16];
#pragma unroll
                            for (int q = 0; q < 4; ++q) { const f32x4 v = orow[q]; o[4 * q] = v.x; o[4 * q + 1] = v.y; o[4 * q + 2] = v.z; o[4 * q + 3] = v.w; }
                            float ss = 0.f;
#pragma unroll
                            for (int e = 0; e < 16; ++e) ss += o[e] * o[e];
                            const float rs = rsqrtf(oct_sum(ss) * (1.0f / 128.0f) + RMS_EPS);
                            float g0[8], g1[8]; unpack8(*(const GAS v4u*)(Z + (size_t)row * DINE + 3072 + c0), g0); unpack8(*(const GAS v4u*)(Z + (size_t)row * DINE + 3072 + c0 + 8), g1);
                            float r0[8], r1[8];
#pragma unroll
                            for (int e = 0; e < 8; ++e) { r0[e] = o[e] * rs * nw[c0 + e] * siluf(g0[e]); r1[e] = o[8 + e] * rs * nw[c0 + 8 + e] * siluf(g1[e]); }
                            *(GAS v4u*)(OB + (size_t)row * DM + c0) = pack8(r0); *(GAS v4u*)(OB + (size_t)row * DM + c0 + 8) = pack8(r1);
                        }
                        {
                            const GAS f32x4* yrow = (const GAS f32x4*)(YRAW + (size_t)row * 1024 + c0);
                            float y[16];
#pragma unroll
                            for (int q = 0; q < 4; ++q) { const f32x4 v = yrow[q]; y[4 * q] = v.x; y[4 * q + 1] = v.y; y[4 * q + 2] = v.z; y[4 * q + 3] = v.w; }
                            float sm = 0.f;
#pragma unroll
                            for (int e = 0; e < 16; ++e) sm += y[e];
                            const float mean = quad_sum(sm) * (1.0f / 64.0f); float sv = 0.f;
#pragma unroll
                            for (int e = 0; e < 16; ++e) { const float d = y[e] - mean; sv += d * d; }
                            const float rstd = rsqrtf(quad_sum(sv) * (1.0f / 64.0f) + GN_EPS);
                            const bf16* zv = Z + (size_t)row * DINE + 4096 + 2048 + c0;
                            float v0[8], v1[8], p0[8], p1[8]; unpack8(*(const GAS v4u*)zv, v0); unpack8(*(const GAS v4u*)(zv + 8), v1);
                            if (t > 0) { unpack8(*(const GAS v4u*)(zv - DINE), p0); unpack8(*(const GAS v4u*)(zv - DINE + 8), p1); }
                            else {
#pragma unroll
                                for (int e = 0; e < 8; ++e) { p0[e] = s >= NPB ? st_shift[(size_t)(s - NPB) * DRP + 2048 + c0 + e] : 0.f; p1[e] = s >= NPB ? st_shift[(size_t)(s - NPB) * DRP + 2048 + c0 + 8 + e] : 0.f; } }
                            const float rk = RKB[(size_t)row * 16 + (lane >> 2)];
                            const GAS f32x4* grow = (const GAS f32x4*)(SG + (size_t)row * 3072 + 2048 + c0);
                            float gt_[16];
#pragma unroll
                            for (int q = 0; q < 4; ++q) { const f32x4 v = grow[q]; gt_[4 * q] = v.x; gt_[4 * q + 1] = v.y; gt_[4 * q + 2] = v.z; gt_[4 * q + 3] = v.w; }
                            float r0[8], r1[8];
#pragma unroll
                            for (int e = 0; e < 8; ++e) {
                                const float va = v0[e] + (p0[e] - v0[e]) * mu[c0 + e], vb = v1[e] + (p1[e] - v1[e]) * mu[c0 + 8 + e];
                                r0[e] = ((y[e] - mean) * rstd * lnw[c0 + e] + lnb[c0 + e] + rk * va) * gt_[e];
                                r1[e] = ((y[8 + e] - mean) * rstd * lnw[c0 + 8 + e] + lnb[c0 + 8 + e] + rk * vb) * gt_[8 + e]; }
                            *(GAS v4u*)(OB + (size_t)row * DM + 1024 + c0) = pack8(r0); *(GAS v4u*)(OB + (size_t)row * DM + 1024 + c0 + 8) = pack8(r1);
                        }
                    }
                }
                END_PH;
            }
        } else {
            if (IN_PH && !DIS_A2) { PHASE_ENV
                pg8::Gemm g{HN, (const bf16*)(ws + WS_WFI) + (size_t)l * 2 * DFF * DM, M, 2 * DFF, DM, DM, DM, 0}; pg8::StaticOrder S; S.init(M, 2 * DFF, G, bx);
                pg8::EpiSwiGLU E{ACT, DFF};
                pg8::gemm_phase<pg8::EpiSwiGLU, pg8::StaticOrder, true, true>(lds + RING_OFF, g, S, E);
            }
            END_PH;
        }
        if (IN_PH && !DIS_F) { PHASE_ENV
            const bf16* A = mixer ? OB : ACT; const int K = mixer ? DM : DFF;
            const bf16* Bt = mixer ? (even ? (const bf16*)(ws + WS_WOE) : (const bf16*)(ws + WS_WOO)) + (size_t)j * DM * DM : (const bf16*)(ws + WS_WFO) + (size_t)l * DM * DFF;
            pg8::Gemm g{A, Bt, M, DM, K, K, K, 0}; pg8::StaticOrder S; S.init(M, DM, G, bx);
            pg8::EpiF32 E{MIX, DM, nullptr};
            pg8::gemm_phase<pg8::EpiF32, pg8::StaticOrder, true, true>(lds + RING_OFF, g, S, E);
        }
        END_PH;
        if (IN_PH && !DIS_G) { PHASE_ENV
            const float* wpost = (mixer ? AIN(9) : AIN(11)) + (size_t)l * DM;
            const float* wpre = mixer ? AIN(10) + (size_t)l * DM : AIN(8) + (size_t)(l + 1 < 4 ? l + 1 : 0) * DM;
            if (hl < 7) { for (int row = gw; row < M; row += NGW) norm_row<true, true>(out + (size_t)row * DM, MIX + (size_t)row * DM, out + (size_t)row * DM, wpost, wpre, HN + (size_t)row * DM, lane); }
            else { for (int row = gw; row < M; row += NGW) norm_row<true, false>(out + (size_t)row * DM, MIX + (size_t)row * DM, out + (size_t)row * DM, wpost, wpre, HN + (size_t)row * DM, lane); }
        }
        END_PH;
    }
}

extern "C" void kernel_launch(void* const* d_in, const int* in_sizes, int n_in, void* d_out, int out_size, void* d_ws, size_t ws_size, hipStream_t stream) {
    static int grid = 0;
    if (grid == 0) {
        if (n_in != 38 || (size_t)out_size != O_END || ws_size < WS_END) { fprintf(stderr, "kernel_launch: unexpected sizes: n_in %d out %d ws %zu (need %zu)\n", n_in, out_size, ws_size, (size_t)WS_END); grid = -1; return; }
        int dev = 0, cus = 0, per_cu = 0;
        if (hipGetDevice(&dev) != hipSuccess || hipDeviceGetAttribute(&cus, hipDeviceAttributeMultiprocessorCount, dev) != hipSuccess) { grid = -1; return; }
        if (hipFuncSetAttribute((const void*)mega_fwd, hipFuncAttributeMaxDynamicSharedMemorySize, LDS_BYTES) != hipSuccess) { fprintf(stderr, "kernel_launch: hipFuncSetAttribute failed\n"); grid = -1; return; }
        if (hipOccupancyMaxActiveBlocksPerMultiprocessor(&per_cu, (const void*)mega_fwd, NTHR, LDS_BYTES) != hipSuccess || per_cu < 1) fprintf(stderr, "kernel_launch: occupancy query says %d\n", per_cu);
        (void)hipGetLastError();
        grid = cus;
    }
    if (grid < 0) return;
    (void)hipMemsetAsync((char*)d_ws + WS_CTL, 0, CTL_BYTES, stream);
    Args a{};
    for (int i = 0; i < 38; ++i) a.in[i] = (const float*)d_in[i];
    a.out = (float*)d_out; a.ws = (unsigned char*)d_ws;
#if MK_ONE_LAUNCH
    a.ph_lo = 0; a.ph_hi = N_PHASES;
    hipLaunchKernelGGL(mega_fwd, dim3(grid), dim3(NTHR), LDS_BYTES, stream, a);
#else
    for (int p = 0; p < N_PHASES; ++p) { a.ph_lo = p; a.ph_hi = p + 1; hipLaunchKernelGGL(mega_fwd, dim3(grid), dim3(NTHR), LDS_BYTES, stream, a); }
#endif
}
```

Before: 8.801 ms.

## Split-K tail tiles of output GEMM and double-buffer recurrence scans

Adds an FOrder schedule for the output projection GEMM. When the grid is 256 workgroups, the 32 prompt row-tiles are done as whole tiles, while the decode rows' 8 tiles are split across 8 K-partitions. The partial sums are written to a new workspace buffer and summed inside the following norm phase. Separately, the HGRN recurrence is rewritten with double-buffered LDS staging, register prefetch of the next chunk, packed f32x2 state updates, and a different tile width. The retention decode units are also regrouped (ret_unit<4> with twice as many units), and REP_* repeat loops are added around phases. The changes target the load imbalance of the tail tiles and stalls in the scan, at the cost of extra partial-sum traffic and more LDS use.

```diff
diff --git a/kernel.hip b/kernel.hip
--- a/kernel.hip
+++ b/kernel.hip
@@ -13,17 +13,33 @@
 __host__ __device__ __forceinline__ void stage_rc(int b, int& R, int& C) { const int st = b / 1024, sb = b % 1024, swz = sb ^ (((sb >> 9) & 1) << 5); R = (st >> 1) * 16 + swz / 64; C = (st & 1) * 32 + (swz % 64) / 2; }
 __host__ __device__ __forceinline__ int perm32(int rho) { const int n = rho >> 4, i = rho & 15; return 8 * (i >> 2) + 4 * n + (i & 3); }
 
-struct Unit { int pm, pn; };
+struct Unit { int pm, pn, kt0, nt, part; };
 struct Gemm { const bf16_t* A; const bf16_t* Bt; int M, N, K, lda, ldb, amask; };
 
 struct StaticOrder {
-    int nM, nN, nwg, G, c;
-    __host__ __device__ void init(int M, int N, int G_, int c_) { nM = M / BM; nN = N / BM; nwg = nM * nN; G = G_; c = c_; }
-    __host__ __device__ bool next(int i, Unit& u) const {
-        const long L = (long)i * G + c; if (L >= nwg) return false;
+    int nM, nN, nwg, G, c, ntK;
+    __host__ __device__ void init(int M, int N, int G_, int c_, int K_) { nM = M / BM; nN = N / BM; nwg = nM * nN; G = G_; c = c_; ntK = K_ / BK; }
+    __host__ __device__ __forceinline__ bool next(int i, Unit& u) const {
+        u.pm = 0; u.pn = 0; u.kt0 = 0; u.nt = ntK; u.part = -1; const long L = (long)i * G + c; if (L >= nwg) return false;
         int wgid = (int)L; { const int q = nwg / NXCD, r = nwg % NXCD, xcd = wgid % NXCD, off = wgid / NXCD; wgid = (xcd < r ? xcd * (q + 1) : r * (q + 1) + (xcd - r) * q) + off; }
         const int nig = WGM * nN, gid = wgid / nig, fm = gid * WGM, gsz = (nM - fm) < WGM ? (nM - fm) : WGM;
-        u.pm = fm + ((wgid % nig) % gsz); u.pn = (wgid % nig) / gsz; return true;
+        u.pm = fm + ((wgid % nig) % gsz); u.pn = (wgid % nig) / gsz; u.kt0 = 0; u.nt = ntK; u.part = -1; return true;
+    }
+    __device__ __forceinline__ void a_ready(const Unit&) const {}
+    __device__ __forceinline__ void done(const Unit&) const {}
+};
+
+struct FOrder {
+    StaticOrder s0; bool split; int c, ntK;
+    __host__ __device__ void init(int M, int N, int G_, int c_, int K_) { split = (G_ == 256 && M == 9216 && N == 2048); c = c_; ntK = K_ / BK; s0.init(split ? 8192 : M, N, G_, c_, K_); }
+    __host__ __device__ __forceinline__ bool next(int i, Unit& u) const {
+        Unit a; const bool oka = s0.next(i, a);
+        const int lu = c >> 3, pi = c & 7;
+        const int pairs = ntK >> 1, q = pairs >> 3, r = pairs & 7;
+        const int p0 = pi < 8 - r ? pi * q : (8 - r) * q + (pi - (8 - r)) * (q + 1), np = pi < 8 - r ? q : q + 1;
+        const bool piece = split && i == 1;
+        u.pm = piece ? 32 + (lu >> 3) : a.pm; u.pn = piece ? (lu & 7) : a.pn; u.kt0 = piece ? 2 * p0 : a.kt0; u.nt = piece ? 2 * np : a.nt; u.part = piece ? pi : a.part;
+        return split ? (i <= 1) : oka;
     }
     __device__ __forceinline__ void a_ready(const Unit&) const {}
     __device__ __forceinline__ void done(const Unit&) const {}
@@ -58,9 +74,10 @@
 
 struct EpiF32 {
     static constexpr bool PERM = false, AFTER_DRAIN = false;
-    float* C; int ldc; const float* bias;
+    float* C; int ldc; const float* bias; float* P; size_t pstride; int prow0;
     __device__ __forceinline__ void operator()(const f32x4 (&acc)[2][2][4][2], const Unit& u, int wr, int wc, int fr, int fq) const {
         const int row0 = u.pm * BM + wr * 64 + fr, col0 = u.pn * BM + wc * 32 + 4 * fq;
+        float* C = u.part >= 0 ? P + (size_t)u.part * pstride - (size_t)prow0 * ldc : this->C;
         f32x4 bv[2][2];
 #pragma unroll
         for (int bj = 0; bj < 2; ++bj)
@@ -95,7 +112,6 @@
 template <class Epi, class Sched, bool ALIGN_EPI = false, bool SP2 = false>
 __device__ __forceinline__ void gemm_phase(PG8_LAS unsigned char* lds, const Gemm g, const Sched& S, const Epi& E) {
     int tid_ = threadIdx.x; asm volatile("" : "+v"(tid_)); const int tid = tid_, wid = __builtin_amdgcn_readfirstlane(tid >> 6), lane = tid & 63, wr = wid >> 2, wc = wid & 3, fr = lane & 15, fq = lane >> 4;
-    const int K = g.K, nt = K / BK;
     unsigned voffA[2], voffB[2];
 #pragma unroll
     for (int i = 0; i < 2; ++i) { int R, C; stage_rc(tid * 16 + i * 8192, R, C); const int Rb = Epi::PERM ? ((R & ~31) + perm32(R & 31)) : R;
@@ -129,7 +145,7 @@
 #pragma unroll
                 for (int n = 0; n < 2; ++n) acc[a][b][m][n] = (f32x4){0.f, 0.f, 0.f, 0.f};
     bf16x8 At[4][2], B0[2][2], B1[2][2];
-    const char* cA = (const char*)g.A + (size_t)cur.pm * tstepA + (size_t)((cur.pn & g.amask) * 512); const char* cB = (const char*)g.Bt + (size_t)cur.pn * tstepB;
+    const char* cA = (const char*)g.A + (size_t)cur.pm * tstepA + (size_t)((cur.pn & g.amask) * 512) + (size_t)cur.kt0 * kstep; const char* cB = (const char*)g.Bt + (size_t)cur.pn * tstepB + (size_t)cur.kt0 * kstep;
     S.a_ready(cur);
     if constexpr (SP2) {
         PG8_STAGE(PG8_SB(0, 0), cB, voffB); PG8_STAGE(PG8_SB(0, 1), cB + hstepB, voffB); PG8_STAGE(PG8_SA(0, 0), cA, voffA); PG8_STAGE(PG8_SA(0, 1), cA + hstepA, voffA);
@@ -146,7 +162,8 @@
     }
     for (;;) {
         const bool has_next = S.next(ui + 1, nxt);
-        const char* nA = has_next ? (const char*)g.A + (size_t)nxt.pm * tstepA + (size_t)((nxt.pn & g.amask) * 512) : cA; const char* nB = has_next ? (const char*)g.Bt + (size_t)nxt.pn * tstepB : cB;
+        const char* nA = has_next ? (const char*)g.A + (size_t)nxt.pm * tstepA + (size_t)((nxt.pn & g.amask) * 512) + (size_t)nxt.kt0 * kstep : cA; const char* nB = has_next ? (const char*)g.Bt + (size_t)nxt.pn * tstepB + (size_t)nxt.kt0 * kstep : cB;
+        const int nt = cur.nt;
         for (int t = 0; t < nt; t += 2) {
             const bool last = (t == nt - 2);
             const char* a1 = cA + (size_t)(t + 1) * kstep;
@@ -212,6 +229,9 @@
 }
 }
 
+#ifndef REP_RWSCAN
+#define REP_RWSCAN 1
+#endif
 constexpr int DM = 2048, NPB = 4, SEQ = 2048, NDB = 128, DSEQ = 8;
 constexpr int MP = NPB * SEQ, MS = NDB * DSEQ, M = MP + MS, NSEQ = NPB + NDB;
 constexpr int DINE = 7424, DINO = 6144, DRP = 3328, DFF = 5632;
@@ -256,7 +276,8 @@
 constexpr size_t WS_ORAW = WS_SG + (size_t)M * 3072 * 4;
 constexpr size_t WS_YRAW = WS_ORAW + (size_t)M * 1024 * 4;
 constexpr size_t WS_RK = WS_YRAW + (size_t)M * 1024 * 4;
-constexpr size_t WS_END = WS_RK + (size_t)M * 16 * 4;
+constexpr size_t WS_PART = WS_RK + (size_t)M * 16 * 4;
+constexpr size_t WS_END = WS_PART + 8ull * MS * DM * 4;
 static_assert(WS_HN % 256 == 0 && WS_Z % 256 == 0 && WS_SG % 256 == 0, "alignment");
 constexpr int CW_BAR = 4096;
 
@@ -272,6 +293,7 @@
 typedef float f32x4 __attribute__((ext_vector_type(4)));
 typedef float f32x2 __attribute__((ext_vector_type(2)));
 #define LDS_WAIT() asm volatile("s_waitcnt lgkmcnt(0)" ::: "memory")
+#define LBAR() do { asm volatile("s_waitcnt lgkmcnt(0)" ::: "memory"); __builtin_amdgcn_s_barrier(); asm volatile("" ::: "memory"); } while (0)
 __device__ __forceinline__ unsigned f2bf(float f) { unsigned u = __builtin_bit_cast(unsigned, f); return (u + 0x7fffu + ((u >> 16) & 1u)) >> 16; }
 __device__ __forceinline__ unsigned pk2(float lo, float hi) { return f2bf(lo) | (f2bf(hi) << 16); }
 __device__ __forceinline__ float bf2f(bf16 b) { return __uint_as_float((unsigned)b << 16); }
@@ -389,7 +411,7 @@
 }
 
 template <bool HAS_MIX, bool HAS_HN>
-__device__ __forceinline__ void norm_row(const float* xin, const float* mix, float* xout, const float* wpost, const float* wpre, bf16* hn, int lane) {
+__device__ __forceinline__ void norm_row(const float* xin, const float* mix, float* xout, const float* wpost, const float* wpre, bf16* hn, int lane, int nparts = 1, size_t pstride = 0) {
     const GAS f32x4* xr = (const GAS f32x4*)xin + lane;
     f32x4 x[8];
 #pragma unroll
@@ -398,7 +420,13 @@
         const GAS f32x4* mr = (const GAS f32x4*)mix + lane; const GAS f32x4* wp = (const GAS f32x4*)wpost + lane;
         f32x4 m[8]; float s = 0.f;
 #pragma unroll
-        for (int jj = 0; jj < 8; ++jj) { m[jj] = mr[64 * jj]; s += (m[jj].x * m[jj].x + m[jj].y * m[jj].y) + (m[jj].z * m[jj].z + m[jj].w * m[jj].w); }
+        for (int jj = 0; jj < 8; ++jj) m[jj] = mr[64 * jj];
+        for (int p = 1; p < nparts; ++p) {
+            const GAS f32x4* pr = (const GAS f32x4*)(mix + (size_t)p * pstride) + lane;
+#pragma unroll
+            for (int jj = 0; jj < 8; ++jj) m[jj] = m[jj] + pr[64 * jj]; }
+#pragma unroll
+        for (int jj = 0; jj < 8; ++jj) s += (m[jj].x * m[jj].x + m[jj].y * m[jj].y) + (m[jj].z * m[jj].z + m[jj].w * m[jj].w);
         const float rs = rsqrtf(wave_sum(s) * (1.0f / DM) + RMS_EPS);
 #pragma unroll
         for (int jj = 0; jj < 8; ++jj) { const f32x4 w = wp[64 * jj]; x[jj] = x[jj] + m[jj] * rs * w; }
@@ -417,171 +445,251 @@
     }
 }
 
-template <int VPL>
+template <int N> __device__ __forceinline__ void lds_vec(const LAS float* p, float (&o)[N]) {
+    if constexpr (N == 2) { const f32x2 v = *(const LAS f32x2*)p; o[0] = v.x; o[1] = v.y; }
+    else {
+#pragma unroll
+        for (int i = 0; i < N / 4; ++i) { const f32x4 v = *(const LAS f32x4*)(p + 4 * i); o[4 * i] = v.x; o[4 * i + 1] = v.y; o[4 * i + 2] = v.z; o[4 * i + 3] = v.w; } }
+}
+template <int CPL>
 __device__ __forceinline__ void hgrn_unit(LAS float* L, const bf16* Z, int j, int s, int h, int vs, const float* st_in, float* st_out, float* ORAW, const float* lbraw, int tid) {
-    constexpr int TB = VPL == 1 ? 32 : 8, NV = 16 * VPL;
-    LAS float* Q = L; LAS float* K = Q + TB * 128; LAS float* F = K + TB * 128; LAS float* V = F + TB * 128; LAS float* OP = V + TB * NV;
+    constexpr int TB = CPL == 1 ? 16 : 8, NV = 16 * CPL, NVG = NV / 8, NG = TB * NVG, BUF = TB * (3 * 128 + NV), OPB = 8 * TB * NV;
+    LAS float* Q = L; LAS float* K = Q + TB * 128; LAS float* F = K + TB * 128; LAS float* V = F + TB * 128; LAS float* OP = L + 2 * BUF; LAS float* DUM = OP + 2 * OPB;
     const int T = seq_T(s), row0 = seq_row0(s);
     const int w = tid >> 6, lane = tid & 63, vl = lane >> 2, dl = lane & 3, dk0 = 16 * w + 4 * dl;
-    const int vcol0 = vs * NV + vl * VPL;
-    float S[VPL][4];
-#pragma unroll
-    for (int c = 0; c < VPL; ++c)
-#pragma unroll
-        for (int e = 0; e < 4; ++e) S[c][e] = st_in ? st_in[(size_t)(dk0 + e) * 128 + vcol0 + c] : 0.f;
-    const int ptt = tid >> 4, pd8 = (tid & 15) * 8;
+    const int vcol0 = vs * NV + vl * CPL;
+    f32x2 S0[CPL], S1[CPL];
+#pragma unroll
+    for (int c = 0; c < CPL; ++c) { S0[c] = (f32x2){0.f, 0.f}; S1[c] = S0[c];
+        if (st_in) { S0[c].x = st_in[(size_t)(dk0 + 0) * 128 + vcol0 + c]; S0[c].y = st_in[(size_t)(dk0 + 1) * 128 + vcol0 + c]; S1[c].x = st_in[(size_t)(dk0 + 2) * 128 + vcol0 + c]; S1[c].y = st_in[(size_t)(dk0 + 3) * 128 + vcol0 + c]; } }
+    const int ptt = tid >> 4, pd8 = (tid & 15) * 8; const bool pact = ptt < TB;
+    const int gtt = tid / NVG, gc8 = (tid % NVG) * 8; const bool gact = tid < NG;
     float lb[8];
 #pragma unroll
     for (int e = 0; e < 8; ++e) lb[e] = (j == 0) ? 0.f : sigm(lbraw[1024 + h * 128 + pd8 + e] - lbraw[h * 128 + pd8 + e]);
-    for (int t0 = 0; t0 < T; t0 += TB) {
-        __syncthreads();
-        if (ptt < TB) {
-            const bf16* zr = Z + (size_t)(row0 + t0 + ptt) * DINE + h * 128 + pd8;
-            float zq[8], zf[8]; unpack8(*(const GAS v4u*)zr, zq); unpack8(*(const GAS v4u*)(zr + 1024), zf);
-            float q[8], k[8], f[8];
-#pragma unroll
-            for (int e = 0; e < 8; ++e) { q[e] = siluf(zq[e]); const float ex = __expf(-zf[e]); const float sg = 1.0f / (1.0f + ex); f[e] = lb[e] + (1.0f - lb[e]) * sg; k[e] = (1.0f - lb[e]) * (ex < 1e30f ? ex * sg : 1.0f); }
-            LAS f32x4* qd = (LAS f32x4*)(Q + ptt * 128 + pd8); LAS f32x4* kd = (LAS f32x4*)(K + ptt * 128 + pd8); LAS f32x4* fd = (LAS f32x4*)(F + ptt * 128 + pd8);
-            qd[0] = (f32x4){q[0], q[1], q[2], q[3]}; qd[1] = (f32x4){q[4], q[5], q[6], q[7]};
-            kd[0] = (f32x4){k[0], k[1], k[2], k[3]}; kd[1] = (f32x4){k[4], k[5], k[6], k[7]};
-            fd[0] = (f32x4){f[0], f[1], f[2], f[3]}; fd[1] = (f32x4){f[4], f[5], f[6], f[7]};
+    v4u rq = (v4u){0u, 0u, 0u, 0u}, rf = rq, rv = rq;
+#define HG_LOAD(t0_) do { if (pact) { const bf16* zr_ = Z + (size_t)(row0 + (t0_) + ptt) * DINE + h * 128 + pd8; rq = *(const GAS v4u*)zr_; rf = *(const GAS v4u*)(zr_ + 1024); } \
+        if (gact) rv = *(const GAS v4u*)(Z + (size_t)(row0 + (t0_) + gtt) * DINE + 2048 + h * 128 + vs * NV + gc8); } while (0)
+#define HG_RD(q_, k_, f_, v_, tt_) do { q_ = *(const LAS f32x4*)(Q + bo + (tt_) * 128 + dk0); k_ = *(const LAS f32x4*)(K + bo + (tt_) * 128 + dk0); f_ = *(const LAS f32x4*)(F + bo + (tt_) * 128 + dk0); \
+        if constexpr (CPL == 1) v_[0] = vreg[(tt_)]; else lds_vec<CPL>(V + bo + (tt_) * NV + vl * CPL, v_); __builtin_amdgcn_sched_barrier(0); } while (0)
+#define HG_STEP(q_, k_, f_, v_, tt_) do { _Pragma("unroll") for (int c = 0; c < CPL; ++c) { const f32x2 vb_ = (f32x2){v_[c], v_[c]}; \
+            S0[c] = (f32x2){f_.x, f_.y} * S0[c] + (f32x2){k_.x, k_.y} * vb_; S1[c] = (f32x2){f_.z, f_.w} * S1[c] + (f32x2){k_.z, k_.w} * vb_; \
+            const f32x2 t_ = S0[c] * (f32x2){q_.x, q_.y} + S1[c] * (f32x2){q_.z, q_.w}; const float o_ = quad_sum(t_.x + t_.y); \
+            if constexpr (CPL == 1) { okeep[(tt_) & 3] = (dl == ((tt_) >> 2)) ? o_ : okeep[(tt_) & 3]; } else opw[(tt_) * NV + c] = o_; } } while (0)
+#define HG_XFORM(bo_) do { if (pact) { \
+            float zq[8], zf[8]; unpack8(rq, zq); unpack8(rf, zf); float q[8], k[8], f[8]; \
+            _Pragma("unroll") for (int e = 0; e < 8; ++e) { q[e] = siluf(zq[e]); const float ex = __expf(-zf[e]); const float sg = 1.0f / (1.0f + ex); f[e] = lb[e] + (1.0f - lb[e]) * sg; k[e] = (1.0f - lb[e]) * (ex < 1e30f ? ex * sg : 1.0f); } \
+            LAS f32x4* qd = (LAS f32x4*)(Q + (bo_) + ptt * 128 + pd8); LAS f32x4* kd = (LAS f32x4*)(K + (bo_) + ptt * 128 + pd8); LAS f32x4* fd = (LAS f32x4*)(F + (bo_) + ptt * 128 + pd8); \
+            qd[0] = (f32x4){q[0], q[1], q[2], q[3]}; qd[1] = (f32x4){q[4], q[5], q[6], q[7]}; kd[0] = (f32x4){k[0], k[1], k[2], k[3]}; kd[1] = (f32x4){k[4], k[5], k[6], k[7]}; \
+            fd[0] = (f32x4){f[0], f[1], f[2], f[3]}; fd[1] = (f32x4){f[4], f[5], f[6], f[7]}; } \
+        if (gact) { float v8[8]; unpack8(rv, v8); \
+            if constexpr (CPL == 1) { _Pragma("unroll") for (int e = 0; e < 8; ++e) V[(bo_) + (gc8 + e) * TB + gtt] = v8[e]; }     \
+            else { LAS f32x4* vd = (LAS f32x4*)(V + (bo_) + gtt * NV + gc8); vd[0] = (f32x4){v8[0], v8[1], v8[2], v8[3]}; vd[1] = (f32x4){v8[4], v8[5], v8[6], v8[7]}; } } } while (0)
+    HG_LOAD(0);
+    HG_XFORM(0);
+    LBAR();
+    for (int t0 = 0, pb = 0; t0 < T; t0 += TB, pb ^= 1) {
+        const int bo = pb * BUF, oo = pb * OPB; const bool more = t0 + TB < T;
+        LAS float* opw = (dl == 0) ? OP + oo + w * TB * NV + vl * CPL : DUM + lane;
+        if (more) HG_LOAD(t0 + TB);
+        {
+            f32x4 qa, ka, fa, qb, kb, fb; float va[CPL], vb[CPL]; float vreg[16]; f32x4 okeep = (f32x4){0.f, 0.f, 0.f, 0.f};
+            if constexpr (CPL == 1) lds_vec<16>(V + bo + vl * TB, vreg);
+            HG_RD(qa, ka, fa, va, 0);
+#pragma unroll
+            for (int tt = 0; tt < TB; tt += 2) {
+                HG_RD(qb, kb, fb, vb, tt + 1);
+                HG_STEP(qa, ka, fa, va, tt);
+                if (tt + 2 < TB) HG_RD(qa, ka, fa, va, tt + 2);
+                HG_STEP(qb, kb, fb, vb, tt + 1);
+            }
+            if constexpr (CPL == 1) *(LAS f32x4*)(OP + oo + (w * 16 + vl) * TB + 4 * dl) = okeep;
         }
-        for (int idx = tid; idx < TB * NV; idx += NTHR) { const int tt = idx / NV, c = idx - tt * NV; V[idx] = bf2f(Z[(size_t)(row0 + t0 + tt) * DINE + 2048 + h * 128 + vs * NV + c]); }
-        __syncthreads();
-#pragma unroll 2
-        for (int tt = 0; tt < TB; ++tt) {
-            const f32x4 q4 = *(const LAS f32x4*)(Q + tt * 128 + dk0), k4 = *(const LAS f32x4*)(K + tt * 128 + dk0), f4 = *(const LAS f32x4*)(F + tt * 128 + dk0);
-#pragma unroll
-            for (int c = 0; c < VPL; ++c) {
-                const float v = V[tt * NV + vl * VPL + c]; float o = 0.f;
-#pragma unroll
-                for (int e = 0; e < 4; ++e) { S[c][e] = f4[e] * S[c][e] + k4[e] * v; o += S[c][e] * q4[e]; }
-                o = quad_sum(o);
-                if (dl == 0) OP[(w * TB + tt) * NV + vl * VPL + c] = o;
-            }
-        }
-        __syncthreads();
+        if (more) HG_XFORM((pb ^ 1) * BUF);
+        LBAR();
         for (int idx = tid; idx < TB * NV; idx += NTHR) { const int tt = idx / NV, c = idx - tt * NV; float o = 0.f;
 #pragma unroll
-            for (int ww = 0; ww < 8; ++ww) o += OP[(ww * TB + tt) * NV + c];
+            for (int ww = 0; ww < 8; ++ww) o += (CPL == 1) ? OP[oo + (ww * 16 + c) * TB + tt] : OP[oo + (ww * TB + tt) * NV + c];
             ORAW[(size_t)(row0 + t0 + tt) * 1024 + h * 128 + vs * NV + c] = o; }
     }
-#pragma unroll
-    for (int c = 0; c < VPL; ++c)
-#pragma unroll
-        for (int e = 0; e < 4; ++e) st_out[(size_t)(dk0 + e) * 128 + vcol0 + c] = S[c][e];
+#undef HG_XFORM
+#undef HG_LOAD
+#undef HG_RD
+#undef HG_STEP
+#pragma unroll
+    for (int c = 0; c < CPL; ++c) { st_out[(size_t)(dk0 + 0) * 128 + vcol0 + c] = S0[c].x; st_out[(size_t)(dk0 + 1) * 128 + vcol0 + c] = S0[c].y; st_out[(size_t)(dk0 + 2) * 128 + vcol0 + c] = S1[c].x; st_out[(size_t)(dk0 + 3) * 128 + vcol0 + c] = S1[c].y; }
+    LBAR();
 }
 
 struct RwkvP { const float *mu, *kk, *ka, *rk; };
 template <int RPL>
 __device__ __forceinline__ void rwkv_unit(LAS float* L, const bf16* Z, const float* SG, const RwkvP P, int s, int h, int rbase, bool write_rk, const float* st_shift, const float* st_in, float* st_out, float* YRAW, float* RK, int tid) {
-    constexpr int TB = RPL == 1 ? 32 : 8, NR = 16 * RPL;
-    LAS float* Wd = L; LAS float* KK = Wd + TB * 64; LAS float* KA = KK + TB * 64; LAS float* KB = KA + TB * 64; LAS float* R = KB + TB * 64; LAS float* Vv = R + TB * 64; LAS float* Yo = Vv + TB * NR;
+    constexpr int TB = RPL == 1 ? 16 : 8, NR = 16 * RPL, BUF = TB * (5 * 64 + NR + 2), YB = TB * NR;
+    LAS float* Wd = L; LAS float* KK = Wd + TB * 64; LAS float* KA = KK + TB * 64; LAS float* KB = KA + TB * 64; LAS float* R = KB + TB * 64; LAS float* Vv = R + TB * 64; LAS float* C12 = Vv + TB * NR; LAS float* Yo = L + 2 * BUF; LAS float* DUM = Yo + 2 * YB;
     const int T = seq_T(s), row0 = seq_row0(s);
-    const int w = tid >> 6, lane = tid & 63, il = tid >> 4, jp = tid & 15;
-    float S[RPL][4];
-    if (tid < 256) {
-#pragma unroll
-        for (int rr = 0; rr < RPL; ++rr) { f32x4 v = (f32x4){0.f, 0.f, 0.f, 0.f}; if (st_in) v = *(const GAS f32x4*)(st_in + (size_t)(rbase + il + 16 * rr) * 64 + 4 * jp);
-            S[rr][0] = v.x; S[rr][1] = v.y; S[rr][2] = v.z; S[rr][3] = v.w; }
-    }
-    const int colr = h * 64 + lane;
-    const float mu_r = P.mu[colr], mu_k = P.mu[1024 + colr], mu_v = P.mu[2048 + colr], c_kk = P.kk[colr], c_ka = P.ka[colr], c_rk = P.rk[colr];
-    for (int t0 = 0; t0 < T; t0 += TB) {
-        __syncthreads();
-        for (int tt = w; tt < TB; tt += 8) {
-            const int t = t0 + tt, row = row0 + t;
-            const bf16* zb = Z + (size_t)row * DINE + 4096 + colr;
-            const float r0 = bf2f(zb[0]), k0 = bf2f(zb[1024]), v0 = bf2f(zb[2048]);
-            float pr = 0.f, pk = 0.f, pv = 0.f;
-            if (t > 0) { pr = bf2f(zb[-DINE]); pk = bf2f(zb[1024 - DINE]); pv = bf2f(zb[2048 - DINE]); }
-            else if (st_shift) { pr = st_shift[colr]; pk = st_shift[1024 + colr]; pv = st_shift[2048 + colr]; }
-            const float r = r0 + (pr - r0) * mu_r, kb = k0 + (pk - k0) * mu_k, v = v0 + (pv - v0) * mu_v;
-            const float wpre = SG[(size_t)row * 3072 + colr], apre = SG[(size_t)row * 3072 + 1024 + colr];
-            const float wdec = __expf(-0.6065306597f * sigm(wpre)), a = sigm(apre);
-            float kk = kb * c_kk; const float n2 = wave_sum(kk * kk); kk = kk / fmaxf(sqrtf(n2), 1e-12f);
-            const float kbm = kb * (1.0f + (a - 1.0f) * c_ka);
-            const float rk = wave_sum(r * kbm * c_rk);
-            Wd[tt * 64 + lane] = wdec; KK[tt * 64 + lane] = kk; KA[tt * 64 + lane] = kk * a; KB[tt * 64 + lane] = kbm; R[tt * 64 + lane] = r;
-            if (lane >= rbase && lane < rbase + NR) Vv[tt * NR + lane - rbase] = v;
-            if (write_rk && lane == 0) RK[(size_t)row * 16 + h] = rk;
-        }
-        __syncthreads();
+    const int il = tid >> 4, jp = tid & 15;
+    f32x2 S01[RPL], S23[RPL];
+#pragma unroll
+    for (int rr = 0; rr < RPL; ++rr) { S01[rr] = (f32x2){0.f, 0.f}; S23[rr] = S01[rr]; }
+    if (tid < 256 && st_in) {
+#pragma unroll
+        for (int rr = 0; rr < RPL; ++rr) { const f32x4 v = *(const GAS f32x4*)(st_in + (size_t)(rbase + il + 16 * rr) * 64 + 4 * jp); S01[rr] = (f32x2){v.x, v.y}; S23[rr] = (f32x2){v.z, v.w}; }
+    }
+    const int ptt = tid >> 4, part = tid & 15, col4 = h * 64 + 4 * part; const bool pact = ptt < TB;
+    const f32x4 mu_r = *(const GAS f32x4*)(P.mu + col4), mu_k = *(const GAS f32x4*)(P.mu + 1024 + col4), mu_v = *(const GAS f32x4*)(P.mu + 2048 + col4);
+    const f32x4 c_kk = *(const GAS f32x4*)(P.kk + col4), c_ka = *(const GAS f32x4*)(P.ka + col4), c_rk = *(const GAS f32x4*)(P.rk + col4);
+    v2u zr = (v2u){0u, 0u}, zk = zr, zv = zr, yr = zr, yk = zr, yv = zr; f32x4 fr = (f32x4){0.f, 0.f, 0.f, 0.f}, fk = fr, fv = fr, wp = fr, ap = fr; bool prevf = false;
+#define RW_LOAD(t0_) do { if (pact) { const int t_ = (t0_) + ptt; const size_t row_ = (size_t)(row0 + t_); const bf16* zb_ = Z + row_ * DINE + 4096 + col4; \
+            zr = *(const GAS v2u*)zb_; zk = *(const GAS v2u*)(zb_ + 1024); zv = *(const GAS v2u*)(zb_ + 2048); prevf = false; \
+            if (t_ > 0) { yr = *(const GAS v2u*)(zb_ - DINE); yk = *(const GAS v2u*)(zb_ + 1024 - DINE); yv = *(const GAS v2u*)(zb_ + 2048 - DINE); } \
+            else { prevf = true; if (st_shift) { fr = *(const GAS f32x4*)(st_shift + col4); fk = *(const GAS f32x4*)(st_shift + 1024 + col4); fv = *(const GAS f32x4*)(st_shift + 2048 + col4); } \
+                   else { fr = (f32x4){0.f, 0.f, 0.f, 0.f}; fk = fr; fv = fr; } } \
+            wp = *(const GAS f32x4*)(SG + row_ * 3072 + col4); ap = *(const GAS f32x4*)(SG + row_ * 3072 + 1024 + col4); } } while (0)
+#define RW_RD(w_, kk_, ka_, kb_, r_, v_, c_, tt_) do { const int o_ = bo + (tt_) * 64 + 4 * jp; w_ = *(const LAS f32x4*)(Wd + o_); kk_ = *(const LAS f32x4*)(KK + o_); ka_ = *(const LAS f32x4*)(KA + o_); kb_ = *(const LAS f32x4*)(KB + o_); r_ = *(const LAS f32x4*)(R + o_); \
+        c_ = *(const LAS f32x2*)(C12 + bo + (tt_) * 2); \
+        _Pragma("unroll") for (int rr = 0; rr < RPL; ++rr) v_[rr] = Vv[bo + (tt_) * NR + il + 16 * rr]; __builtin_amdgcn_sched_barrier(0); } while (0)
+#define RW_STEP(w_, kk_, ka_, kb_, r_, v_, c_, tt_) do { _Pragma("unroll") for (int rr = 0; rr < RPL; ++rr) { \
+            const f32x2 p_ = S01[rr] * (f32x2){kk_.x, kk_.y} + S23[rr] * (f32x2){kk_.z, kk_.w}; const f32x2 q_ = S01[rr] * (f32x2){r_.x, r_.y} + S23[rr] * (f32x2){r_.z, r_.w}; \
+            const f32x2 vb_ = (f32x2){v_[rr], v_[rr]}; \
+            const f32x2 u01_ = S01[rr] * (f32x2){w_.x, w_.y} + vb_ * (f32x2){kb_.x, kb_.y}, u23_ = S23[rr] * (f32x2){w_.z, w_.w} + vb_ * (f32x2){kb_.z, kb_.w}; \
+            const float sa_ = -row16_sum(p_.x + p_.y); const float qs_ = row16_sum(q_.x + q_.y); const f32x2 sb_ = (f32x2){sa_, sa_}; \
+            S01[rr] = u01_ + sb_ * (f32x2){ka_.x, ka_.y}; S23[rr] = u23_ + sb_ * (f32x2){ka_.z, ka_.w}; \
+            yw[(tt_) * NR + 16 * rr] = qs_ + sa_ * c_.x + v_[rr] * c_.y; } } while (0)
+#define RW_XFORM(bo_, t0_) do { if (pact) { \
+            const f32x4 r0 = (f32x4){bflo(zr.x), bfhi(zr.x), bflo(zr.y), bfhi(zr.y)}, k0 = (f32x4){bflo(zk.x), bfhi(zk.x), bflo(zk.y), bfhi(zk.y)}, v0 = (f32x4){bflo(zv.x), bfhi(zv.x), bflo(zv.y), bfhi(zv.y)}; \
+            f32x4 pr = fr, pk = fk, pv = fv; \
+            if (!prevf) { pr = (f32x4){bflo(yr.x), bfhi(yr.x), bflo(yr.y), bfhi(yr.y)}; pk = (f32x4){bflo(yk.x), bfhi(yk.x), bflo(yk.y), bfhi(yk.y)}; pv = (f32x4){bflo(yv.x), bfhi(yv.x), bflo(yv.y), bfhi(yv.y)}; } \
+            const f32x4 r = r0 + (pr - r0) * mu_r, kb = k0 + (pk - k0) * mu_k, v = v0 + (pv - v0) * mu_v; \
+            f32x4 wd, a; \
+            _Pragma("unroll") for (int e = 0; e < 4; ++e) { wd[e] = __expf(-0.6065306597f * sigm(wp[e])); a[e] = sigm(ap[e]); } \
+            f32x4 kk = kb * c_kk; const float n2 = row16_sum((kk.x * kk.x + kk.y * kk.y) + (kk.z * kk.z + kk.w * kk.w)); \
+            kk = kk * (1.0f / fmaxf(sqrtf(n2), 1e-12f)); \
+            const f32x4 kbm = kb * (1.0f + (a - 1.0f) * c_ka); \
+            const f32x4 rkv = r * kbm * c_rk; const float rk = row16_sum((rkv.x + rkv.y) + (rkv.z + rkv.w)); \
+            const f32x4 kav = kk * a; const f32x4 e1 = kav * r, e2 = kbm * r; const float c1 = row16_sum((e1.x + e1.y) + (e1.z + e1.w)), c2 = row16_sum((e2.x + e2.y) + (e2.z + e2.w)); \
+            const int o_ = (bo_) + ptt * 64 + 4 * part; \
+            *(LAS f32x4*)(Wd + o_) = wd; *(LAS f32x4*)(KK + o_) = kk; *(LAS f32x4*)(KA + o_) = kav; *(LAS f32x4*)(KB + o_) = kbm; *(LAS f32x4*)(R + o_) = r * wd; if (part == 0) *(LAS f32x2*)(C12 + (bo_) + ptt * 2) = (f32x2){c1, c2}; \
+            if (4 * part >= rbase && 4 * part < rbase + NR) *(LAS f32x4*)(Vv + (bo_) + ptt * NR + 4 * part - rbase) = v; \
+            if (write_rk && part == 0) RK[(size_t)(row0 + (t0_) + ptt) * 16 + h] = rk; } } while (0)
+    RW_LOAD(0);
+    RW_XFORM(0, 0);
+    LBAR();
+    for (int t0 = 0, pb = 0; t0 < T; t0 += TB, pb ^= 1) {
+        const int bo = pb * BUF, oo = pb * YB; const bool more = t0 + TB < T;
+        LAS float* yw = (jp == 0) ? Yo + oo + il : DUM + (tid & 255);
+        if (more) RW_LOAD(t0 + TB);
         if (tid < 256) {
-#pragma unroll 2
-            for (int tt = 0; tt < TB; ++tt) {
-                const f32x4 w4 = *(const LAS f32x4*)(Wd + tt * 64 + 4 * jp), kk4 = *(const LAS f32x4*)(KK + tt * 64 + 4 * jp), ka4 = *(const LAS f32x4*)(KA + tt * 64 + 4 * jp),
-                            kb4 = *(const LAS f32x4*)(KB + tt * 64 + 4 * jp), r4 = *(const LAS f32x4*)(R + tt * 64 + 4 * jp);
-#pragma unroll
-                for (int rr = 0; rr < RPL; ++rr) {
-                    const float v = Vv[tt * NR + il + 16 * rr];
-                    float sa = (S[rr][0] * kk4.x + S[rr][1] * kk4.y) + (S[rr][2] * kk4.z + S[rr][3] * kk4.w);
-                    sa = -row16_sum(sa);
-                    S[rr][0] = S[rr][0] * w4.x + (sa * ka4.x + v * kb4.x); S[rr][1] = S[rr][1] * w4.y + (sa * ka4.y + v * kb4.y);
-                    S[rr][2] = S[rr][2] * w4.z + (sa * ka4.z + v * kb4.z); S[rr][3] = S[rr][3] * w4.w + (sa * ka4.w + v * kb4.w);
-                    float y = (S[rr][0] * r4.x + S[rr][1] * r4.y) + (S[rr][2] * r4.z + S[rr][3] * r4.w);
-                    y = row16_sum(y);
-                    if (jp == 0) Yo[tt * NR + il + 16 * rr] = y;
-                }
+            f32x4 wa, kka, kaa, kba, ra, wb, kkb, kab, kbb, rb; f32x2 ca, cb; float va[RPL], vb[RPL];
+            RW_RD(wa, kka, kaa, kba, ra, va, ca, 0);
+#pragma unroll
+            for (int tt = 0; tt < TB; tt += 2) {
+                RW_RD(wb, kkb, kab, kbb, rb, vb, cb, tt + 1);
+                RW_STEP(wa, kka, kaa, kba, ra, va, ca, tt);
+                if (tt + 2 < TB) RW_RD(wa, kka, kaa, kba, ra, va, ca, tt + 2);
+                RW_STEP(wb, kkb, kab, kbb, rb, vb, cb, tt + 1);
             }
         }
-        __syncthreads();
-        for (int idx = tid; idx < TB * NR; idx += NTHR) { const int tt = idx / NR, i = idx - tt * NR; YRAW[(size_t)(row0 + t0 + tt) * 1024 + h * 64 + rbase + i] = Yo[idx]; }
-    }
+        if (more) RW_XFORM((pb ^ 1) * BUF, t0 + TB);
+        LBAR();
+        for (int idx = tid; idx < TB * NR; idx += NTHR) { const int tt = idx / NR, i = idx - tt * NR; YRAW[(size_t)(row0 + t0 + tt) * 1024 + h * 64 + rbase + i] = Yo[oo + idx]; }
+    }
+#undef RW_XFORM
+#undef RW_LOAD
+#undef RW_RD
+#undef RW_STEP
     if (tid < 256) {
 #pragma unroll
-        for (int rr = 0; rr < RPL; ++rr) *(GAS f32x4*)(st_out + (size_t)(rbase + il + 16 * rr) * 64 + 4 * jp) = (f32x4){S[rr][0], S[rr][1], S[rr][2], S[rr][3]};
-    }
-}
-
-template <int VPL>
+        for (int rr = 0; rr < RPL; ++rr) *(GAS f32x4*)(st_out + (size_t)(rbase + il + 16 * rr) * 64 + 4 * jp) = (f32x4){S01[rr].x, S01[rr].y, S23[rr].x, S23[rr].y};
+    }
+    LBAR();
+}
+
+template <int CPL>
 __device__ __forceinline__ void ret_unit(LAS float* L, const bf16* Z, const f32x2* ROT, int s, int h, int vs, const float* st_in, float* st_out, float* ORAW, int tid) {
-    constexpr int TB = VPL == 1 ? 32 : 8, NV = 16 * VPL;
-    LAS float* Q = L; LAS float* K = Q + TB * 256; LAS float* V = K + TB * 256; LAS float* OP = V + TB * NV;
+    constexpr int TB = CPL == 1 ? 16 : 8, NV = 16 * CPL, NVG = NV / 8, NG = TB * NVG, BUF = TB * (512 + NV), OPB = 8 * TB * NV;
+    LAS float* Q = L; LAS float* K = Q + TB * 256; LAS float* V = K + TB * 256; LAS float* OP = L + 2 * BUF; LAS float* DUM = OP + 2 * OPB;
     const int T = seq_T(s), row0 = seq_row0(s), pbase = s < NPB ? 0 : 2048;
     const int w = tid >> 6, lane = tid & 63, vl = lane >> 2, dl = lane & 3, dk0 = 32 * w + 8 * dl;
-    const int vcol0 = vs * NV + vl * VPL;
-    const float gamma = 1.0f - exp2f(-5.0f - (float)h);
-    float S[VPL][8];
-#pragma unroll
-    for (int c = 0; c < VPL; ++c)
-#pragma unroll
-        for (int e = 0; e < 8; ++e) S[c][e] = st_in ? st_in[(size_t)(dk0 + e) * 256 + vcol0 + c] : 0.f;
-    for (int t0 = 0; t0 < T; t0 += TB) {
-        __syncthreads();
-        for (int idx = tid; idx < TB * 128; idx += NTHR) {
-            const int tt = idx >> 7, pi = idx & 127; const size_t zo = (size_t)(row0 + t0 + tt) * DINO + h * 256 + 2 * pi;
-            const f32x2 sc = ROT[(size_t)(pbase + t0 + tt) * 128 + pi];
-            const unsigned qw = *(const GAS unsigned*)(Z + zo), kw = *(const GAS unsigned*)(Z + zo + 1024);
-            const float q1 = bflo(qw), q2 = bfhi(qw), k1 = bflo(kw) * 0.0625f, k2 = bfhi(kw) * 0.0625f;
-            *(LAS f32x2*)(Q + tt * 256 + 2 * pi) = (f32x2){q1 * sc.y - q2 * sc.x, q2 * sc.y + q1 * sc.x};
-            *(LAS f32x2*)(K + tt * 256 + 2 * pi) = (f32x2){k1 * sc.y - k2 * sc.x, k2 * sc.y + k1 * sc.x};
+    const int vcol0 = vs * NV + vl * CPL;
+    const float lg2 = log2f(1.0f - exp2f(-5.0f - (float)h)), gTB = exp2f(lg2 * (float)TB);
+    f32x2 S[CPL][4];
+#pragma unroll
+    for (int c = 0; c < CPL; ++c)
+#pragma unroll
+        for (int e = 0; e < 4; ++e) { S[c][e] = (f32x2){0.f, 0.f}; if (st_in) { S[c][e].x = st_in[(size_t)(dk0 + 2 * e) * 256 + vcol0 + c]; S[c][e].y = st_in[(size_t)(dk0 + 2 * e + 1) * 256 + vcol0 + c]; } }
+    const int ptt = tid >> 4, pseg = tid & 15; const bool pact = ptt < TB;
+    const int gtt = tid / NVG, gc8 = (tid % NVG) * 8; const bool gact = tid < NG;
+    const float qs = exp2f(lg2 * (float)(ptt + 1)), ks = 0.0625f * exp2f(-lg2 * (float)(ptt + 1));
+    v4u rq0 = (v4u){0u, 0u, 0u, 0u}, rq1 = rq0, rk0 = rq0, rk1 = rq0, rv = rq0; f32x4 rt[4];
+#pragma unroll
+    for (int i = 0; i < 4; ++i) rt[i] = (f32x4){0.f, 0.f, 0.f, 0.f};
+#define RT_LOAD(t0_) do { if (pact) { const bf16* zr_ = Z + (size_t)(row0 + (t0_) + ptt) * DINO + h * 256 + 16 * pseg; rq0 = *(const GAS v4u*)zr_; rq1 = *(const GAS v4u*)(zr_ + 8); rk0 = *(const GAS v4u*)(zr_ + 1024); rk1 = *(const GAS v4u*)(zr_ + 1032); \
+            const GAS f32x4* tp_ = (const GAS f32x4*)(ROT + (size_t)(pbase + (t0_) + ptt) * 128 + 8 * pseg); rt[0] = tp_[0]; rt[1] = tp_[1]; rt[2] = tp_[2]; rt[3] = tp_[3]; } \
+        if (gact) rv = *(const GAS v4u*)(Z + (size_t)(row0 + (t0_) + gtt) * DINO + 2048 + h * 256 + vs * NV + gc8); } while (0)
+#define RT_RD(qa_, qb_, ka_, kb_, v_, tt_) do { qa_ = *(const LAS f32x4*)(Q + bo + (tt_) * 256 + dk0); qb_ = *(const LAS f32x4*)(Q + bo + (tt_) * 256 + dk0 + 4); ka_ = *(const LAS f32x4*)(K + bo + (tt_) * 256 + dk0); kb_ = *(const LAS f32x4*)(K + bo + (tt_) * 256 + dk0 + 4); \
+        if constexpr (CPL == 1) v_[0] = vreg[(tt_)]; else lds_vec<CPL>(V + bo + (tt_) * NV + vl * CPL, v_); __builtin_amdgcn_sched_barrier(0); } while (0)
+#define RT_STEP(qa_, qb_, ka_, kb_, v_, tt_) do { _Pragma("unroll") for (int c = 0; c < CPL; ++c) { const f32x2 vb_ = (f32x2){v_[c], v_[c]}; \
+            S[c][0] += (f32x2){ka_.x, ka_.y} * vb_; S[c][1] += (f32x2){ka_.z, ka_.w} * vb_; S[c][2] += (f32x2){kb_.x, kb_.y} * vb_; S[c][3] += (f32x2){kb_.z, kb_.w} * vb_; \
+            const f32x2 t_ = (S[c][0] * (f32x2){qa_.x, qa_.y} + S[c][1] * (f32x2){qa_.z, qa_.w}) + (S[c][2] * (f32x2){qb_.x, qb_.y} + S[c][3] * (f32x2){qb_.z, qb_.w}); \
+            const float o_ = quad_sum(t_.x + t_.y); if constexpr (CPL == 1) { okeep[(tt_) & 3] = (dl == ((tt_) >> 2)) ? o_ : okeep[(tt_) & 3]; } else opw[(tt_) * NV + c] = o_; } } while (0)
+#define RT_XFORM(bo_) do { if (pact) { \
+            float q[16], k[16]; { float t8[8]; unpack8(rq0, t8); \
+                _Pragma("unroll") for (int e = 0; e < 8; ++e) q[e] = t8[e] * qs; \
+                unpack8(rq1, t8); \
+                _Pragma("unroll") for (int e = 0; e < 8; ++e) q[8 + e] = t8[e] * qs; \
+                unpack8(rk0, t8); \
+                _Pragma("unroll") for (int e = 0; e < 8; ++e) k[e] = t8[e] * ks; \
+                unpack8(rk1, t8); \
+                _Pragma("unroll") for (int e = 0; e < 8; ++e) k[8 + e] = t8[e] * ks; } \
+            float qo[16], ko[16]; \
+            _Pragma("unroll") for (int p = 0; p < 8; ++p) { const float sn = (p & 1) ? rt[p >> 1].z : rt[p >> 1].x, cs = (p & 1) ? rt[p >> 1].w : rt[p >> 1].y; \
+                qo[2 * p] = q[2 * p] * cs - q[2 * p + 1] * sn; qo[2 * p + 1] = q[2 * p + 1] * cs + q[2 * p] * sn; \
+                ko[2 * p] = k[2 * p] * cs - k[2 * p + 1] * sn; ko[2 * p + 1] = k[2 * p + 1] * cs + k[2 * p] * sn; } \
+            LAS f32x4* qd = (LAS f32x4*)(Q + (bo_) + ptt * 256 + 16 * pseg); LAS f32x4* kd = (LAS f32x4*)(K + (bo_) + ptt * 256 + 16 * pseg); \
+            _Pragma("unroll") for (int i = 0; i < 4; ++i) { qd[i] = (f32x4){qo[4 * i], qo[4 * i + 1], qo[4 * i + 2], qo[4 * i + 3]}; kd[i] = (f32x4){ko[4 * i], ko[4 * i + 1], ko[4 * i + 2], ko[4 * i + 3]}; } } \
+        if (gact) { float v8[8]; unpack8(rv, v8); \
+            if constexpr (CPL == 1) { _Pragma("unroll") for (int e = 0; e < 8; ++e) V[(bo_) + (gc8 + e) * TB + gtt] = v8[e]; } \
+            else { LAS f32x4* vd = (LAS f32x4*)(V + (bo_) + gtt * NV + gc8); vd[0] = (f32x4){v8[0], v8[1], v8[2], v8[3]}; vd[1] = (f32x4){v8[4], v8[5], v8[6], v8[7]}; } } } while (0)
+    RT_LOAD(0);
+    RT_XFORM(0);
+    LBAR();
+    for (int t0 = 0, pb = 0; t0 < T; t0 += TB, pb ^= 1) {
+        const int bo = pb * BUF, oo = pb * OPB; const bool more = t0 + TB < T;
+        LAS float* opw = (dl == 0) ? OP + oo + w * TB * NV + vl * CPL : DUM + lane;
+        if (more) RT_LOAD(t0 + TB);
+        {
+            f32x4 qa0, qa1, ka0, ka1, qb0, qb1, kb0, kb1; float va[CPL], vb[CPL]; float vreg[16]; f32x4 okeep = (f32x4){0.f, 0.f, 0.f, 0.f};
+            if constexpr (CPL == 1) lds_vec<16>(V + bo + vl * TB, vreg);
+            RT_RD(qa0, qa1, ka0, ka1, va, 0);
+#pragma unroll
+            for (int tt = 0; tt < TB; tt += 2) {
+                RT_RD(qb0, qb1, kb0, kb1, vb, tt + 1);
+                RT_STEP(qa0, qa1, ka0, ka1, va, tt);
+                if (tt + 2 < TB) RT_RD(qa0, qa1, ka0, ka1, va, tt + 2);
+                RT_STEP(qb0, qb1, kb0, kb1, vb, tt + 1);
+            }
+            if constexpr (CPL == 1) *(LAS f32x4*)(OP + oo + (w * 16 + vl) * TB + 4 * dl) = okeep;
         }
-        for (int idx = tid; idx < TB * NV; idx += NTHR) { const int tt = idx / NV, c = idx - tt * NV; V[idx] = bf2f(Z[(size_t)(row0 + t0 + tt) * DINO + 2048 + h * 256 + vs * NV + c]); }
-        __syncthreads();
-#pragma unroll 2
-        for (int tt = 0; tt < TB; ++tt) {
-            const f32x4 qa = *(const LAS f32x4*)(Q + tt * 256 + dk0), qb = *(const LAS f32x4*)(Q + tt * 256 + dk0 + 4), ka = *(const LAS f32x4*)(K + tt * 256 + dk0), kb = *(const LAS f32x4*)(K + tt * 256 + dk0 + 4);
-            const float q8[8] = {qa.x, qa.y, qa.z, qa.w, qb.x, qb.y, qb.z, qb.w}, k8[8] = {ka.x, ka.y, ka.z, ka.w, kb.x, kb.y, kb.z, kb.w};
-#pragma unroll
-            for (int c = 0; c < VPL; ++c) {
-                const float v = V[tt * NV + vl * VPL + c]; float o = 0.f;
-#pragma unroll
-                for (int e = 0; e < 8; ++e) { S[c][e] = gamma * S[c][e] + k8[e] * v; o += S[c][e] * q8[e]; }
-                o = quad_sum(o);
-                if (dl == 0) OP[(w * TB + tt) * NV + vl * VPL + c] = o;
-            }
-        }
-        __syncthreads();
+#pragma unroll
+        for (int c = 0; c < CPL; ++c)
+#pragma unroll
+            for (int e = 0; e < 4; ++e) S[c][e] = S[c][e] * gTB;
+        if (more) RT_XFORM((pb ^ 1) * BUF);
+        LBAR();
         for (int idx = tid; idx < TB * NV; idx += NTHR) { const int tt = idx / NV, c = idx - tt * NV; float o = 0.f;
 #pragma unroll
-            for (int ww = 0; ww < 8; ++ww) o += OP[(ww * TB + tt) * NV + c];
+            for (int ww = 0; ww < 8; ++ww) o += (CPL == 1) ? OP[oo + (ww * 16 + c) * TB + tt] : OP[oo + (ww * TB + tt) * NV + c];
             ORAW[(size_t)(row0 + t0 + tt) * 1024 + h * 256 + vs * NV + c] = o; }
     }
-#pragma unroll
-    for (int c = 0; c < VPL; ++c)
-#pragma unroll
-        for (int e = 0; e < 8; ++e) st_out[(size_t)(dk0 + e) * 256 + vcol0 + c] = S[c][e];
+#undef RT_XFORM
+#undef RT_LOAD
+#undef RT_RD
+#undef RT_STEP
+#pragma unroll
+    for (int c = 0; c < CPL; ++c)
+#pragma unroll
+        for (int e = 0; e < 4; ++e) { st_out[(size_t)(dk0 + 2 * e) * 256 + vcol0 + c] = S[c][e].x; st_out[(size_t)(dk0 + 2 * e + 1) * 256 + vcol0 + c] = S[c][e].y; }
+    LBAR();
 }
 
 struct LruP { const float *cw, *cb, *lam; };
@@ -599,17 +707,22 @@
         x3 = tap[0]; x2 = tap[1]; x1 = tap[2];
     }
     float hh = h0, A = 1.0f;
-    for (int t = tb; t < tb + n; ++t) {
-        const size_t row = (size_t)(row0 + t);
-        const float x0 = bf2f(Z[row * DINO + 5120 + ch]);
-        const float xc = cb + ((cw0 * x3 + cw1 * x2) + (cw2 * x1 + cw3 * x0));
-        const float rg = sigm(SG[row * 2048 + ch]), ig = sigm(SG[row * 2048 + 1024 + ch]);
-        const float a = __expf(-8.0f * rg * lam_sp);
-        const float mult = (prompt && t == 0) ? 1.0f : sqrtf(fmaxf(1.0f - a * a, 0.f));
-        hh = a * hh + mult * ig * xc; A *= a;
-        if (WRITE) { const float y = bf2f(Z[row * DINO + 4096 + ch]); const float u = 0.7978845608f * (y + 0.044715f * y * y * y);
-            O[row * 2048 + 1024 + ch] = (bf16)f2bf(hh * y * sigm(2.0f * u)); }
-        x3 = x2; x2 = x1; x1 = x0;
+    for (int t8 = tb; t8 < tb + n; t8 += 8) {
+        float xs[8], pa[8], px[8], yb[8];
+#pragma unroll
+        for (int u = 0; u < 8; ++u) { const size_t row = (size_t)(row0 + t8 + u); xs[u] = bf2f(Z[row * DINO + 5120 + ch]); pa[u] = SG[row * 2048 + ch]; px[u] = SG[row * 2048 + 1024 + ch]; yb[u] = WRITE ? bf2f(Z[row * DINO + 4096 + ch]) : 0.f; }
+#pragma unroll
+        for (int u = 0; u < 8; ++u) {
+            const float x0 = xs[u];
+            const float xc = cb + ((cw0 * x3 + cw1 * x2) + (cw2 * x1 + cw3 * x0));
+            const float rg = sigm(pa[u]), ig = sigm(px[u]);
+            const float a = __expf(-8.0f * rg * lam_sp);
+            const float mult = (prompt && (t8 + u) == 0) ? 1.0f : sqrtf(fmaxf(1.0f - a * a, 0.f));
+            hh = a * hh + mult * ig * xc; A *= a;
+            if (WRITE) { const float y = yb[u]; const float uu = 0.7978845608f * (y + 0.044715f * y * y * y);
+                O[(size_t)(row0 + t8 + u) * 2048 + 1024 + ch] = (bf16)f2bf(hh * y * sigm(2.0f * uu)); }
+            x3 = x2; x2 = x1; x1 = x0;
+        }
     }
     return (f32x2){A, hh};
 }
@@ -647,6 +760,51 @@
 #endif
 #ifndef DIS_G
 #define DIS_G 0
+#endif
+#ifndef REP_P0
+#define REP_P0 1
+#endif
+#ifndef REP_A
+#define REP_A 1
+#endif
+#ifndef REP_B
+#define REP_B 1
+#endif
+#ifndef REP_C
+#define REP_C 1
+#endif
+#ifndef REP_D
+#define REP_D 1
+#endif
+#ifndef REP_E
+#define REP_E 1
+#endif
+#ifndef REP_A2
+#define REP_A2 1
+#endif
+#ifndef REP_F
+#define REP_F 1
+#endif
+#ifndef REP_G
+#define REP_G 1
+#endif
+#ifndef REP_BE_P
+#define REP_BE_P 1
+#endif
+#ifndef REP_BE_D
+#define REP_BE_D 1
+#endif
+#ifndef REP_BO_P
+#define REP_BO_P 1
+#endif
+#ifndef REP_BO_D
+#define REP_BO_D 1
+#endif
+#ifndef REP_DE_P
+#define REP_DE_P 1
+#endif
+#ifndef REP_DE_D
+#define REP_DE_D 1
 #endif
 constexpr int N_PHASES = 39;
 
@@ -677,7 +835,7 @@
     const f32x2* ROT = (const f32x2*)(ws + WS_ROT); (void)HN; (void)Z; (void)OB; (void)MIX; (void)ACT; (void)SA; (void)SG; (void)ORAW; (void)YRAW; (void)RKB; (void)ROT;
 #define AIN(k) (ap->in[k])
 
-    if (IN_PH && !DIS_P0) { PHASE_ENV
+    if (IN_PH && !DIS_P0) for (int rep_ = 0; rep_ < REP_P0; ++rep_) { PHASE_ENV
         LAS unsigned char* scr = lds + RING_OFF + wave * 9216;
         constexpr int I_IE = (DM / 64) * (DINE / 64), I_OE = (DM / 64) * (DM / 64), I_IO = (DM / 64) * (DINO / 64), I_FI = (DM / 64) * (2 * DFF / 64), I_FO = (DFF / 64) * (DM / 64);
         constexpr int NITEMS = 2 * I_IE + 2 * I_OE + 2 * I_IO + 2 * I_OE + 4 * I_FI + 4 * I_FO;
@@ -715,15 +873,15 @@
     for (int hl = 0; hl < 8; ++hl) {
         const int l = hl >> 1, j = l >> 1; const bool mixer = (hl & 1) == 0, even = (l & 1) == 0;
         if (mixer) {
-            if (IN_PH && !DIS_A) { PHASE_ENV
+            if (IN_PH && !DIS_A) for (int rep_ = 0; rep_ < REP_A; ++rep_) { PHASE_ENV
                 const int N = even ? DINE : DINO;
                 const bf16* Bt = even ? (const bf16*)(ws + WS_WIE) + (size_t)j * DINE * DM : (const bf16*)(ws + WS_WIO) + (size_t)j * DINO * DM;
-                pg8::Gemm g{HN, Bt, M, N, DM, DM, DM, 0}; pg8::StaticOrder S; S.init(M, N, G, bx);
+                pg8::Gemm g{HN, Bt, M, N, DM, DM, DM, 0}; pg8::StaticOrder S; S.init(M, N, G, bx, DM);
                 pg8::EpiBf16<0> E{Z, N, nullptr, 0, 0, 1.f};
                 pg8::gemm_phase<pg8::EpiBf16<0>, pg8::StaticOrder, true, true>(lds + RING_OFF, g, S, E);
             }
             END_PH;
-            if (IN_PH && !DIS_B) { PHASE_ENV
+            if (IN_PH && !DIS_B) for (int rep_ = 0; rep_ < REP_B; ++rep_) { PHASE_ENV
                 LAS float* L = (LAS float*)(lds + RING_OFF);
                 if (even) {
                     const float* mu = AIN(16) + (size_t)j * DRP; const float* st_shift = AIN(4) + (size_t)j * NDB * DRP;
@@ -746,9 +904,9 @@
                     const float* lbraw = AIN(14);
                     for (int u = bx; u < 256 + 1024; u += G) {
                         if (u < 256) { const int s = u >> 6, h = (u >> 3) & 7, vs = u & 7;
-                            hgrn_unit<1>(L, Z, j, s, h, vs, nullptr, st_out_ptr(out, O_HGRN_P, O_HGRN_S, SZ_HGRN, j, s) + (size_t)h * 16384, ORAW, lbraw, tid); }
+                            for (int r2_ = 0; r2_ < REP_BE_P; ++r2_) hgrn_unit<1>(L, Z, j, s, h, vs, nullptr, st_out_ptr(out, O_HGRN_P, O_HGRN_S, SZ_HGRN, j, s) + (size_t)h * 16384, ORAW, lbraw, tid); }
                         else { const int u2 = u - 256, b = u2 >> 3, h = u2 & 7, s = NPB + b;
-                            hgrn_unit<8>(L, Z, j, s, h, 0, AIN(2) + ((size_t)j * NDB + b) * SZ_HGRN + (size_t)h * 16384, st_out_ptr(out, O_HGRN_P, O_HGRN_S, SZ_HGRN, j, s) + (size_t)h * 16384, ORAW, lbraw, tid); }
+                            for (int r2_ = 0; r2_ < REP_BE_D; ++r2_) hgrn_unit<8>(L, Z, j, s, h, 0, AIN(2) + ((size_t)j * NDB + b) * SZ_HGRN + (size_t)h * 16384, st_out_ptr(out, O_HGRN_P, O_HGRN_S, SZ_HGRN, j, s) + (size_t)h * 16384, ORAW, lbraw, tid); }
                     }
                 } else {
                     const float* cw = AIN(29) + (size_t)j * 4 * 1024; const float* cb = AIN(30) + (size_t)j * 1024; const float* st_conv = AIN(6) + (size_t)j * NDB * SZ_CONV;
@@ -769,33 +927,33 @@
                     }
                     for (int idx = gt; idx < NSEQ * 3 * 1024; idx += NGT) { const int s = idx / 3072, r = (idx - s * 3072) >> 10, c = idx & 1023;
                         st_out_ptr(out, O_CONV_P, O_CONV_S, SZ_CONV, j, s)[r * 1024 + c] = bf2f(Z[(size_t)(seq_row0(s) + seq_T(s) - 3 + r) * DINO + 5120 + c]); }
-                    for (int u = bx; u < 256 + 1024; u += G) {
+                    for (int u = bx; u < 256 + 2048; u += G) {
                         if (u < 256) { const int s = u >> 6, h = (u >> 4) & 3, vs = u & 15;
-                            ret_unit<1>(L, Z, ROT, s, h, vs, nullptr, st_out_ptr(out, O_RET_P, O_RET_S, SZ_RET, j, s) + (size_t)h * 65536, ORAW, tid); }
-                        else { const int u2 = u - 256, b = u2 >> 3, h = (u2 >> 1) & 3, vs = u2 & 1, s = NPB + b;
-                            ret_unit<8>(L, Z, ROT, s, h, vs, AIN(5) + ((size_t)j * NDB + b) * SZ_RET + (size_t)h * 65536, st_out_ptr(out, O_RET_P, O_RET_S, SZ_RET, j, s) + (size_t)h * 65536, ORAW, tid); }
+                            for (int r2_ = 0; r2_ < REP_BO_P; ++r2_) ret_unit<1>(L, Z, ROT, s, h, vs, nullptr, st_out_ptr(out, O_RET_P, O_RET_S, SZ_RET, j, s) + (size_t)h * 65536, ORAW, tid); }
+                        else { const int u2 = u - 256, b = u2 >> 4, h = (u2 >> 2) & 3, vs = u2 & 3, s = NPB + b;
+                            for (int r2_ = 0; r2_ < REP_BO_D; ++r2_) ret_unit<4>(L, Z, ROT, s, h, vs, AIN(5) + ((size_t)j * NDB + b) * SZ_RET + (size_t)h * 65536, st_out_ptr(out, O_RET_P, O_RET_S, SZ_RET, j, s) + (size_t)h * 65536, ORAW, tid); }
                     }
                 }
             }
             END_PH;
-            if (IN_PH && !DIS_C) { PHASE_ENV
+            if (IN_PH && !DIS_C) for (int rep_ = 0; rep_ < REP_C; ++rep_) { PHASE_ENV
                 const int N = even ? 3072 : 2048;
                 const bf16* Bt = even ? (const bf16*)(ws + WS_WLR) + (size_t)j * 3072 * 256 : (const bf16*)(ws + WS_WGT) + (size_t)j * 2048 * 256;
                 const float* bias = even ? (const float*)(ws + WS_BLR) + j * 3072 : (const float*)(ws + WS_BGT) + j * 2048;
-                pg8::Gemm g{SA, Bt, M, N, 256, even ? 256 : 1024, 256, even ? 0 : 3}; pg8::StaticOrder S; S.init(M, N, G, bx);
-                pg8::EpiF32 E{SG, N, bias};
+                pg8::Gemm g{SA, Bt, M, N, 256, even ? 256 : 1024, 256, even ? 0 : 3}; pg8::StaticOrder S; S.init(M, N, G, bx, 256);
+                pg8::EpiF32 E{SG, N, bias, nullptr, 0, 0};
                 pg8::gemm_phase<pg8::EpiF32, pg8::StaticOrder, true, true>(lds + RING_OFF, g, S, E);
             }
             END_PH;
-            if (IN_PH && !DIS_D) { PHASE_ENV
+            if (IN_PH && !DIS_D) for (int rep_ = 0; rep_ < REP_D; ++rep_) { PHASE_ENV
                 LAS float* L = (LAS float*)(lds + RING_OFF);
                 if (even) {
                     const RwkvP P{AIN(16) + (size_t)j * DRP, AIN(22) + (size_t)j * 1024, AIN(23) + (size_t)j * 1024, AIN(24) + (size_t)j * 1024};
                     for (int u = bx; u < 256 + 2048; u += G) {
                         if (u < 256) { const int s = u >> 6, h = (u >> 2) & 15, sl = u & 3;
-                            rwkv_unit<1>(L, Z, SG, P, s, h, sl * 16, sl == 0, nullptr, nullptr, st_out_ptr(out, O_RWKV_P, O_RWKV_S, SZ_RWKV, j, s) + (size_t)h * 4096, YRAW, RKB, tid); }
+                            for (int r2_ = 0; r2_ < REP_DE_P; ++r2_) rwkv_unit<1>(L, Z, SG, P, s, h, sl * 16, sl == 0, nullptr, nullptr, st_out_ptr(out, O_RWKV_P, O_RWKV_S, SZ_RWKV, j, s) + (size_t)h * 4096, YRAW, RKB, tid); }
                         else { const int u2 = u - 256, b = u2 >> 4, h = u2 & 15, s = NPB + b;
-                            rwkv_unit<4>(L, Z, SG, P, s, h, 0, true, AIN(4) + ((size_t)j * NDB + b) * DRP, AIN(3) + ((size_t)j * NDB + b) * SZ_RWKV + (size_t)h * 4096,
+                            for (int r2_ = 0; r2_ < REP_DE_D; ++r2_) rwkv_unit<4>(L, Z, SG, P, s, h, 0, true, AIN(4) + ((size_t)j * NDB + b) * DRP, AIN(3) + ((size_t)j * NDB + b) * SZ_RWKV + (size_t)h * 4096,
                                          st_out_ptr(out, O_RWKV_P, O_RWKV_S, SZ_RWKV, j, s) + (size_t)h * 4096, YRAW, RKB, tid); }
                     }
                 } else {
@@ -838,7 +996,7 @@
             }
             END_PH;
             if (even) {
-                if (IN_PH && !DIS_E) { PHASE_ENV
+                if (IN_PH && !DIS_E) for (int rep_ = 0; rep_ < REP_E; ++rep_) { PHASE_ENV
                     const float* nw = AIN(15) + (size_t)j * 1024; const float* lnw = AIN(25) + (size_t)j * 1024; const float* lnb = AIN(26) + (size_t)j * 1024;
                     const float* mu = AIN(16) + (size_t)j * DRP + 2048; const float* st_shift = AIN(4) + (size_t)j * NDB * DRP;
                     for (int row = gw; row < M; row += NGW) {
@@ -895,26 +1053,30 @@
                 END_PH;
             }
         } else {
-            if (IN_PH && !DIS_A2) { PHASE_ENV
-                pg8::Gemm g{HN, (const bf16*)(ws + WS_WFI) + (size_t)l * 2 * DFF * DM, M, 2 * DFF, DM, DM, DM, 0}; pg8::StaticOrder S; S.init(M, 2 * DFF, G, bx);
+            if (IN_PH && !DIS_A2) for (int rep_ = 0; rep_ < REP_A2; ++rep_) { PHASE_ENV
+                pg8::Gemm g{HN, (const bf16*)(ws + WS_WFI) + (size_t)l * 2 * DFF * DM, M, 2 * DFF, DM, DM, DM, 0}; pg8::StaticOrder S; S.init(M, 2 * DFF, G, bx, DM);
                 pg8::EpiSwiGLU E{ACT, DFF};
                 pg8::gemm_phase<pg8::EpiSwiGLU, pg8::StaticOrder, true, true>(lds + RING_OFF, g, S, E);
             }
             END_PH;
         }
-        if (IN_PH && !DIS_F) { PHASE_ENV
+        if (IN_PH && !DIS_F) for (int rep_ = 0; rep_ < REP_F; ++rep_) { PHASE_ENV
             const bf16* A = mixer ? OB : ACT; const int K = mixer ? DM : DFF;
             const bf16* Bt = mixer ? (even ? (const bf16*)(ws + WS_WOE) : (const bf16*)(ws + WS_WOO)) + (size_t)j * DM * DM : (const bf16*)(ws + WS_WFO) + (size_t)l * DM * DFF;
-            pg8::Gemm g{A, Bt, M, DM, K, K, K, 0}; pg8::StaticOrder S; S.init(M, DM, G, bx);
-            pg8::EpiF32 E{MIX, DM, nullptr};
-            pg8::gemm_phase<pg8::EpiF32, pg8::StaticOrder, true, true>(lds + RING_OFF, g, S, E);
+            pg8::Gemm g{A, Bt, M, DM, K, K, K, 0}; pg8::FOrder S; S.init(M, DM, G, bx, K);
+            pg8::EpiF32 E{MIX, DM, nullptr, (float*)(ws + WS_PART), (size_t)MS * DM, MP};
+            pg8::gemm_phase<pg8::EpiF32, pg8::FOrder, true, true>(lds + RING_OFF, g, S, E);
         }
         END_PH;
-        if (IN_PH && !DIS_G) { PHASE_ENV
+        if (IN_PH && !DIS_G) for (int rep_ = 0; rep_ < REP_G; ++rep_) { PHASE_ENV
             const float* wpost = (mixer ? AIN(9) : AIN(11)) + (size_t)l * DM;
             const float* wpre = mixer ? AIN(10) + (size_t)l * DM : AIN(8) + (size_t)(l + 1 < 4 ? l + 1 : 0) * DM;
-            if (hl < 7) { for (int row = gw; row < M; row += NGW) norm_row<true, true>(out + (size_t)row * DM, MIX + (size_t)row * DM, out + (size_t)row * DM, wpost, wpre, HN + (size_t)row * DM, lane); }
-            else { for (int row = gw; row < M; row += NGW) norm_row<true, false>(out + (size_t)row * DM, MIX + (size_t)row * DM, out + (size_t)row * DM, wpost, wpre, HN + (size_t)row * DM, lane); }
+            const bool split = (G == 256); const float* PART = (const float*)(ws + WS_PART);
+            for (int row = gw; row < M; row += NGW) {
+                const bool sp = split && row >= MP; const float* mixr = sp ? PART + (size_t)(row - MP) * DM : MIX + (size_t)row * DM; const int np = sp ? 8 : 1;
+                if (hl < 7) norm_row<true, true>(out + (size_t)row * DM, mixr, out + (size_t)row * DM, wpost, wpre, HN + (size_t)row * DM, lane, np, (size_t)MS * DM);
+                else norm_row<true, false>(out + (size_t)row * DM, mixr, out + (size_t)row * DM, wpost, wpre, HN + (size_t)row * DM, lane, np, (size_t)MS * DM);
+            }
         }
         END_PH;
     }
```

After: 7.318 ms. 1.2x faster.
